# Kernel tuning notes

Measured on AMD Instinct MI355X. Metric: run time of the kernel, lower is better.

## Reference

```python
"""Hybrid bidirectional encoder trunk (DEPTH layers + final RMSNorm) applied with the same weights to two request groups.

Inputs:
  x_prompt (BATCH, SEQ, D_MODEL), x_sample (DEC_BATCH, DEC_SEQ, D_MODEL)
  rel_bias (N_BUCKETS, H_DIFF) shared T5 relative-position bias table, final_norm_g (D_MODEL,)
  per-layer weights stacked with a leading DEPTH axis.
Outputs: (y_prompt (BATCH, SEQ, D_MODEL), y_sample (DEC_BATCH, DEC_SEQ, D_MODEL)).

Layer: x += W_out( sig(g_a) * W_a(DiffAttn(h)) + sig(g_b) * W_b(MLA(h)) ), h = RMSNorm(x)
       x += W_down( silu(conv3(W_up RMSNorm(x))_gate) * conv3(W_up RMSNorm(x))_up )
All q/k/v, latent, rotary-key and gate columns come from one combined input projection.
"""
import math
import jax, jax.numpy as jnp
from jax import lax

D_MODEL = 4096
BATCH = 4
SEQ = 4096
DEPTH = 1
DEC_BATCH = 2
DEC_SEQ = 8192

H_DIFF = D_MODEL // 256
DH_DIFF = 64
V_DIFF = 2 * DH_DIFF
H_MLA = D_MODEL // 256
Q_LORA = 1024
KV_LORA = 512
QK_NOPE = 128
QK_ROPE = 64
V_MLA = 128
ROPE_THETA = 10000.0
N_BUCKETS = 32
MAX_DISTANCE = 128
D_FF = 11008
CONV_WIDTH = 3
Q_BLOCK = 128
EPS = 1e-6

DIFF_Q_COLS = H_DIFF * 2 * DH_DIFF
DIFF_K_COLS = H_DIFF * 2 * DH_DIFF
DIFF_V_COLS = H_DIFF * V_DIFF
MLA_V_COLS = H_MLA * V_MLA
GATE_COLS = 2 * D_MODEL
IN_COLS = DIFF_Q_COLS + DIFF_K_COLS + DIFF_V_COLS + Q_LORA + KV_LORA + QK_ROPE + GATE_COLS
IN_SPLITS = (
    DIFF_Q_COLS,
    DIFF_Q_COLS + DIFF_K_COLS,
    DIFF_Q_COLS + DIFF_K_COLS + DIFF_V_COLS,
    DIFF_Q_COLS + DIFF_K_COLS + DIFF_V_COLS + Q_LORA,
    DIFF_Q_COLS + DIFF_K_COLS + DIFF_V_COLS + Q_LORA + KV_LORA,
    DIFF_Q_COLS + DIFF_K_COLS + DIFF_V_COLS + Q_LORA + KV_LORA + QK_ROPE,
)


def rmsnorm(x, g):
    xf = x.astype(jnp.float32)
    y = xf * lax.rsqrt(jnp.mean(xf * xf, axis=-1, keepdims=True) + EPS) * g.astype(jnp.float32)
    return y.astype(x.dtype)


def t5_bucket(rel):
    nb = N_BUCKETS // 2
    max_exact = nb // 2
    ret = (rel > 0).astype(jnp.int32) * nb
    n = jnp.abs(rel)
    nf = jnp.maximum(n, max_exact).astype(jnp.float32)
    large = max_exact + (jnp.log(nf / max_exact) / math.log(MAX_DISTANCE / max_exact)
                         * (nb - max_exact)).astype(jnp.int32)
    large = jnp.minimum(large, nb - 1)
    return ret + jnp.where(n < max_exact, n, large)


def to_blocks(t):
    b, s = t.shape[0], t.shape[1]
    return t.reshape((b, s // Q_BLOCK, Q_BLOCK) + t.shape[2:]).swapaxes(0, 1)


def from_blocks(t):
    n, b, q = t.shape[0], t.shape[1], t.shape[2]
    return t.swapaxes(0, 1).reshape((b, n * q) + t.shape[3:])


def rope(x, cos, sin):
    xf = x.astype(jnp.float32)
    x1, x2 = jnp.split(xf, 2, axis=-1)
    return jnp.concatenate([x1 * cos - x2 * sin, x1 * sin + x2 * cos], axis=-1).astype(x.dtype)


def diff_attention(q, k, v, lam, rel_bias):
    s_len = k.shape[1]
    scale = DH_DIFF ** -0.5
    kpos = jnp.arange(s_len, dtype=jnp.int32)
    qb = to_blocks(q)
    nblk = qb.shape[0]

    def one(args):
        qi, bi = args
        qpos = bi * Q_BLOCK + jnp.arange(Q_BLOCK, dtype=jnp.int32)
        bias = rel_bias[t5_bucket(kpos[None, :] - qpos[:, None])]
        bias = bias.astype(jnp.float32).transpose(2, 0, 1)
        s = jnp.einsum('bqhcd,bkhcd->bhcqk', qi, k).astype(jnp.float32) * scale
        p = jax.nn.softmax(s + bias[None, :, None], axis=-1)
        a = p[:, :, 0] - lam * p[:, :, 1]
        return jnp.einsum('bhqk,bkhe->bqhe', a.astype(v.dtype), v)

    out = lax.map(one, (qb, jnp.arange(nblk, dtype=jnp.int32)))
    return from_blocks(out)


def mla_attention(q_nope, q_pe, k_nope, k_pe, v):
    scale = (QK_NOPE + QK_ROPE) ** -0.5

    def one(args):
        qn, qp = args
        s = (jnp.einsum('bqhd,bkhd->bhqk', qn, k_nope)
             + jnp.einsum('bqhr,bkr->bhqk', qp, k_pe)).astype(jnp.float32) * scale
        p = jax.nn.softmax(s, axis=-1)
        return jnp.einsum('bhqk,bkhe->bqhe', p.astype(v.dtype), v)

    out = lax.map(one, (to_blocks(q_nope), to_blocks(q_pe)))
    return from_blocks(out)


def depthwise_conv3(h, w, b):
    hp = jnp.pad(h, ((0, 0), (1, 1), (0, 0)))
    return hp[:, :-2] * w[0] + hp[:, 1:-1] * w[1] + hp[:, 2:] * w[2] + b


def encoder_layer(x, layer_idx, rel_bias, rms_attn_g, w_in, lambda_q1, lambda_k1, lambda_q2,
                  lambda_k2, diff_subln_g, mla_q_norm_g, w_mla_q_up, mla_kv_norm_g, w_mla_kv_up,
                  w_branch_a, w_branch_b, w_out, rms_ffn_g, w_ffn_up, conv_w, conv_b, w_ffn_down):
    b, s_len, _ = x.shape
    h = rmsnorm(x, rms_attn_g)
    proj = h @ w_in
    dq, dk, dv, q_lat, kv_lat, k_pe, gates = jnp.split(proj, IN_SPLITS, axis=-1)

    lambda_init = 0.8 - 0.6 * math.exp(-0.3 * layer_idx)
    f32 = jnp.float32
    lam = (jnp.exp(jnp.sum(lambda_q1.astype(f32) * lambda_k1.astype(f32)))
           - jnp.exp(jnp.sum(lambda_q2.astype(f32) * lambda_k2.astype(f32))) + lambda_init)
    a_out = diff_attention(dq.reshape(b, s_len, H_DIFF, 2, DH_DIFF),
                           dk.reshape(b, s_len, H_DIFF, 2, DH_DIFF),
                           dv.reshape(b, s_len, H_DIFF, V_DIFF), lam, rel_bias)
    a_out = rmsnorm(a_out, diff_subln_g) * (1.0 - lambda_init)
    a_out = a_out.astype(x.dtype).reshape(b, s_len, DIFF_V_COLS)

    q = (rmsnorm(q_lat, mla_q_norm_g) @ w_mla_q_up).reshape(b, s_len, H_MLA, QK_NOPE + QK_ROPE)
    q_nope, q_pe = q[..., :QK_NOPE], q[..., QK_NOPE:]
    kv = (rmsnorm(kv_lat, mla_kv_norm_g) @ w_mla_kv_up).reshape(b, s_len, H_MLA, QK_NOPE + V_MLA)
    k_nope, v_mla = kv[..., :QK_NOPE], kv[..., QK_NOPE:]
    pos = jnp.arange(s_len, dtype=jnp.float32)
    inv_freq = ROPE_THETA ** (-jnp.arange(0, QK_ROPE, 2, dtype=jnp.float32) / QK_ROPE)
    ang = pos[:, None] * inv_freq[None, :]
    cos, sin = jnp.cos(ang), jnp.sin(ang)
    q_pe = rope(q_pe, cos[None, :, None, :], sin[None, :, None, :])
    k_pe = rope(k_pe, cos[None], sin[None])
    b_out = mla_attention(q_nope, q_pe, k_nope, k_pe, v_mla).reshape(b, s_len, MLA_V_COLS)

    g_a, g_b = jnp.split(gates, 2, axis=-1)
    merged = jax.nn.sigmoid(g_a) * (a_out @ w_branch_a) + jax.nn.sigmoid(g_b) * (b_out @ w_branch_b)
    x = x + merged @ w_out

    h2 = rmsnorm(x, rms_ffn_g)
    u = depthwise_conv3(h2 @ w_ffn_up, conv_w, conv_b)
    gate, up = jnp.split(u, 2, axis=-1)
    x = x + (jax.nn.silu(gate) * up) @ w_ffn_down
    return x


def setup_inputs(seed: int = 0) -> dict:
    key = jax.random.key(seed)
    ks = jax.random.split(key, 24)
    f32 = jnp.float32
    L = DEPTH

    def nrm(k, shape, fan_in):
        return jax.random.normal(k, shape, f32) * (fan_in ** -0.5)

    def gain(k, shape):
        return 1.0 + 0.02 * jax.random.normal(k, shape, f32)

    return {
        'x_prompt': jax.random.normal(ks[0], (BATCH, SEQ, D_MODEL), f32),
        'x_sample': jax.random.normal(ks[1], (DEC_BATCH, DEC_SEQ, D_MODEL), f32),
        'rel_bias': 0.5 * jax.random.normal(ks[2], (N_BUCKETS, H_DIFF), f32),
        'final_norm_g': gain(ks[3], (D_MODEL,)),
        'rms_attn_g': gain(ks[4], (L, D_MODEL)),
        'w_in': nrm(ks[5], (L, D_MODEL, IN_COLS), D_MODEL),
        'lambda_q1': 0.1 * jax.random.normal(ks[6], (L, DH_DIFF), f32),
        'lambda_k1': 0.1 * jax.random.normal(ks[7], (L, DH_DIFF), f32),
        'lambda_q2': 0.1 * jax.random.normal(ks[8], (L, DH_DIFF), f32),
        'lambda_k2': 0.1 * jax.random.normal(ks[9], (L, DH_DIFF), f32),
        'diff_subln_g': gain(ks[10], (L, V_DIFF)),
        'mla_q_norm_g': gain(ks[11], (L, Q_LORA)),
        'w_mla_q_up': nrm(ks[12], (L, Q_LORA, H_MLA * (QK_NOPE + QK_ROPE)), Q_LORA),
        'mla_kv_norm_g': gain(ks[13], (L, KV_LORA)),
        'w_mla_kv_up': nrm(ks[14], (L, KV_LORA, H_MLA * (QK_NOPE + V_MLA)), KV_LORA),
        'w_branch_a': nrm(ks[15], (L, DIFF_V_COLS, D_MODEL), DIFF_V_COLS),
        'w_branch_b': nrm(ks[16], (L, MLA_V_COLS, D_MODEL), MLA_V_COLS),
        'w_out': nrm(ks[17], (L, D_MODEL, D_MODEL), D_MODEL),
        'rms_ffn_g': gain(ks[18], (L, D_MODEL)),
        'w_ffn_up': nrm(ks[19], (L, D_MODEL, 2 * D_FF), D_MODEL),
        'conv_w': nrm(ks[20], (L, CONV_WIDTH, 2 * D_FF), CONV_WIDTH),
        'conv_b': 0.02 * jax.random.normal(ks[21], (L, 2 * D_FF), f32),
        'w_ffn_down': nrm(ks[22], (L, D_FF, D_MODEL), D_FF),
    }


def reference(x_prompt, x_sample, rel_bias, final_norm_g, rms_attn_g, w_in, lambda_q1, lambda_k1,
              lambda_q2, lambda_k2, diff_subln_g, mla_q_norm_g, w_mla_q_up, mla_kv_norm_g,
              w_mla_kv_up, w_branch_a, w_branch_b, w_out, rms_ffn_g, w_ffn_up, conv_w, conv_b,
              w_ffn_down):
    def trunk(x):
        for l in range(DEPTH):
            x = encoder_layer(x, l, rel_bias, rms_attn_g[l], w_in[l], lambda_q1[l], lambda_k1[l],
                              lambda_q2[l], lambda_k2[l], diff_subln_g[l], mla_q_norm_g[l],
                              w_mla_q_up[l], mla_kv_norm_g[l], w_mla_kv_up[l], w_branch_a[l],
                              w_branch_b[l], w_out[l], rms_ffn_g[l], w_ffn_up[l], conv_w[l],
                              conv_b[l], w_ffn_down[l])
        return rmsnorm(x, final_norm_g)

    y_prompt = trunk(x_prompt)
    y_sample = trunk(x_sample)
    return (y_prompt, y_sample)
```

## Files before the change

kernel.hip:

```cpp
#include <hip/hip_runtime.h>
#include <cstdio>
#include <cstdint>
#include <cmath>

#ifndef I8_IN
#define I8_IN 1
#endif
#ifndef ATT_CINIT
#define ATT_CINIT 1
#endif
constexpr float CS_DIFF = 0.125f * 1.4426950408889634f;
#ifndef CONV_FUSE
#define CONV_FUSE 1
#endif
#ifndef I8_MID
#define I8_MID 1
#endif
#ifndef I8_UP
#define I8_UP 1
#endif
#ifndef FP8_DOWN
#define FP8_DOWN 1
#endif
constexpr float S_WD = 1024.f, S_ACT8 = 8.f;
#ifndef REP_GEMM
#define REP_GEMM 1
#endif
#ifndef REP_DIFF
#define REP_DIFF 1
#endif
#ifndef REP_MLA
#define REP_MLA 1
#endif
#if REP_GEMM == 1
#define REP_LOOP_GEMM
#else
#define REP_LOOP_GEMM _Pragma("unroll 1") for (int rep = 0; rep < REP_GEMM; ++rep)
#endif
#ifndef MK_PER_STEP_LAUNCH
#define MK_PER_STEP_LAUNCH 0
#endif

typedef unsigned short bf16;
typedef short bf16x8 __attribute__((ext_vector_type(8)));
typedef short s16x4 __attribute__((ext_vector_type(4)));
typedef float f32x4 __attribute__((ext_vector_type(4)));
typedef float f32x2 __attribute__((ext_vector_type(2)));
typedef float f32x16 __attribute__((ext_vector_type(16)));
typedef unsigned u32x4 __attribute__((ext_vector_type(4)));
typedef unsigned u32x2 __attribute__((ext_vector_type(2)));
typedef int i32x4 __attribute__((ext_vector_type(4)));
typedef int i32x8 __attribute__((ext_vector_type(8)));
#define LAS __attribute__((address_space(3)))

__device__ __forceinline__ unsigned cvt_pk_bf16(float lo, float hi) { unsigned r; asm volatile("v_cvt_pk_bf16_f32 %0, %1, %2" : "=v"(r) : "v"(lo), "v"(hi)); return r; }
__device__ __forceinline__ float bf_lo(unsigned w) { return __uint_as_float(w << 16); }
__device__ __forceinline__ float bf_hi(unsigned w) { return __uint_as_float(w & 0xffff0000u); }
__device__ __forceinline__ float clamp448(float x) { return __builtin_fminf(__builtin_fmaxf(x, -448.f), 448.f); }
__device__ __forceinline__ unsigned pack4_fp8(float a, float b, float c, float d) { int w = 0; w = __builtin_amdgcn_cvt_pk_fp8_f32(clamp448(a), clamp448(b), w, false); w = __builtin_amdgcn_cvt_pk_fp8_f32(clamp448(c), clamp448(d), w, true); return (unsigned)w; }
__device__ __forceinline__ unsigned pack4_i8(float a, float b, float c, float d) { const int ia = (int)__builtin_rintf(a), ib = (int)__builtin_rintf(b), ic = (int)__builtin_rintf(c), id = (int)__builtin_rintf(d);
    return (unsigned)(ia & 255) | ((unsigned)(ib & 255) << 8) | ((unsigned)(ic & 255) << 16) | ((unsigned)id << 24); }
__device__ __forceinline__ float fast_sigmoid(float x) { return __builtin_amdgcn_rcpf(1.0f + __builtin_amdgcn_exp2f(-1.4426950408889634f * x)); }

__device__ __forceinline__ int lane_id_fresh() { unsigned ones = ~0u; asm volatile("" : "+s"(ones)); return (int)__builtin_amdgcn_mbcnt_hi(ones, __builtin_amdgcn_mbcnt_lo(ones, 0u)); }

constexpr int DM = 4096, NTOK = 32768, TG = 8192, NGRP = 4;
constexpr int NIN = 16128;
constexpr int C_DQ = 0, C_DK = 2048, C_DV = 4096, C_QLAT = 6144, C_KVLAT = 7168, C_GATE = 7680, C_KPE = 15872;
constexpr int DFF = 11008, NUP = 22016, NQ = 3072, NKV = 4096;
constexpr float EPS = 1e-6f;

constexpr size_t MiB = 1u << 20;
constexpr size_t WS_CTL = 0, CTL_ZERO_BYTES = 1 * MiB;
constexpr size_t WS_COS = 1 * MiB, WS_SIN = 2 * MiB, WS_BIAS = 3 * MiB, WS_LAM = 3 * MiB + 32768;
constexpr size_t WS_CSIN = 3 * MiB + 65536, WS_CSUP = 3 * MiB + 131072, WS_RSH = 3 * MiB + 262144;
constexpr size_t WS_CSQ = 3 * MiB + 320 * 1024, WS_CSKV = 3 * MiB + 336 * 1024, WS_CSA = 3 * MiB + 352 * 1024, WS_CSB = 3 * MiB + 368 * 1024, WS_CSO = 3 * MiB + 384 * 1024;
constexpr size_t WS_RSQL = 3 * MiB + 400 * 1024, WS_RSKVL = 3 * MiB + 432 * 1024, WS_RSA = 3 * MiB + 464 * 1024, WS_RSB = 3 * MiB + 496 * 1024, WS_RSM = 3 * MiB + 528 * 1024;
constexpr size_t EB_IN = I8_IN ? 1 : 2, EB_UP = I8_UP ? 1 : 2, EB_MID = I8_MID ? 1 : 2, EB_DN = FP8_DOWN ? 1 : 2;
constexpr size_t WS_WIN = 4 * MiB, WS_WQ = WS_WIN + (size_t)NIN * DM * EB_IN, WS_WKV = WS_WQ + (size_t)NQ * 1024 * EB_MID, WS_WA = WS_WKV + (size_t)NKV * 512 * EB_MID, WS_WB = WS_WA + (size_t)DM * 2048 * EB_MID,
                 WS_WO = WS_WB + (size_t)DM * 2048 * EB_MID, WS_WUP = WS_WO + (size_t)DM * DM * EB_MID, WS_WD = WS_WUP + (size_t)NUP * DM * EB_UP, WS_WEND = WS_WD + (size_t)DM * DFF * EB_DN;
constexpr size_t WS_ACT = (WS_WEND + MiB - 1) / MiB * MiB;
constexpr size_t WS_H = WS_ACT, WS_P = WS_ACT + 64 * MiB, WS_Q = WS_ACT + 316 * MiB, WS_KV = WS_ACT + 364 * MiB, WS_AO = WS_ACT + 428 * MiB, WS_BO = WS_ACT + 460 * MiB, WS_MG = WS_ACT + 492 * MiB, WS_STASH = WS_ACT + 556 * MiB;
constexpr size_t WS_QL8 = WS_ACT + 588 * MiB, WS_KVL8 = WS_ACT + 596 * MiB, WS_AO8 = WS_ACT + 600 * MiB, WS_BO8 = WS_ACT + 616 * MiB, WS_MG8 = WS_ACT + 632 * MiB;
constexpr size_t WS_MIX_END = WS_ACT + 664 * MiB;
static_assert(WS_P + (size_t)TG * NIN * 2 <= WS_Q, "mixer map");
constexpr size_t WS_HF = WS_ACT, WS_Y = WS_HF + (size_t)NTOK * DM * EB_UP, WS_ACTV = WS_Y + (size_t)(NTOK / 64) * 4 * NUP * 2, WS_FFN_END = WS_ACTV + (size_t)NTOK * DFF * EB_DN;
constexpr size_t WS_X1 = ((WS_MIX_END > WS_FFN_END ? WS_MIX_END : WS_FFN_END) + MiB - 1) / MiB * MiB;
constexpr size_t WS_END = WS_X1 + (size_t)NTOK * DM * 2;
constexpr size_t WS_RSHF = 3 * MiB + 576 * 1024;
static_assert(WS_RSM + 32768 <= WS_RSHF && WS_RSHF + (size_t)NTOK * 4 <= 4 * MiB, "scale arrays");

namespace pg8 {
constexpr int BM = 256, BK = 64, HALF = 128, HTB = HALF * BK * 2, STAGE_BYTES = 8 * HTB, NXCD = 8, WGM = 8;
__host__ __device__ __forceinline__ int lds_byte(int r, int c) { const int st = (r >> 4) * 2 + (c >> 5), rr = r & 15, cc = c & 31, ob = rr * 64 + cc * 2; return st * 1024 + (ob ^ (((ob >> 9) & 1) << 5)); }
__host__ __device__ __forceinline__ void stage_rc(int b, int& R, int& C) { const int st = b / 1024, sb = b % 1024, swz = sb ^ (((sb >> 9) & 1) << 5); R = (st >> 1) * 16 + swz / 64; C = (st & 1) * 32 + (swz % 64) / 2; }
__host__ __device__ __forceinline__ int perm32(int rho) { const int n = rho >> 4, i = rho & 15; return 8 * (i >> 2) + 4 * n + (i & 3); }

struct Unit { int pm, pn; };
struct Gemm { const bf16* A; int lda; const bf16* Bt; int M, N, K; };

struct StaticOrder {
    int nM, nN, nwg, G, c;
    __device__ void init(int M, int N, int G_, int c_) { nM = M / BM; nN = N / BM; nwg = nM * nN; G = G_; c = c_; }
    __device__ bool next(int i, Unit& u) const {
        const long L = (long)i * G + c; if (L >= nwg) return false;
        int wgid = (int)L; { const int q = nwg / NXCD, r = nwg % NXCD, xcd = wgid % NXCD, off = wgid / NXCD; wgid = (xcd < r ? xcd * (q + 1) : r * (q + 1) + (xcd - r) * q) + off; }
        const int nig = WGM * nN, gid = wgid / nig, fm = gid * WGM, gsz = (nM - fm) < WGM ? (nM - fm) : WGM;
        u.pm = fm + ((wgid % nig) % gsz); u.pn = (wgid % nig) / gsz; return true;
    }
};

template <int MODE> struct AccSel { typedef f32x4 T; }; template <> struct AccSel<2> { typedef i32x4 T; };
__device__ __forceinline__ f32x4 tof(f32x4 v) { return v; }
__device__ __forceinline__ f32x4 tof(i32x4 v) { return __builtin_convertvector(v, f32x4); }

template <class Epi, int MODE = 0>
__device__ __forceinline__ void gemm_phase(LAS unsigned char* lds, const Gemm g, const StaticOrder& S, const Epi& E, int tid_in) {
    int tid = tid_in; asm volatile("" : "+v"(tid));
    const int wid = __builtin_amdgcn_readfirstlane(tid >> 6), lane = tid & 63, wr = wid >> 2, wc = wid & 3, fr = lane & 15, fq = lane >> 4;
    int K = g.K, lda = g.lda; asm volatile("" : "+s"(K), "+s"(lda));
    const int nt = K / BK;
    unsigned voffA[2], voffB[2];
#pragma unroll
    for (int i = 0; i < 2; ++i) { int R, C; stage_rc(tid * 16 + i * 8192, R, C); const int Rb = (R & ~31) + perm32(R & 31);
        voffA[i] = (unsigned)(R * lda + C) * 2u; voffB[i] = (unsigned)(Rb * K + C) * 2u; }
    const size_t kstep = (size_t)(BK * 2);
    const size_t hstepA = (size_t)HALF * lda * 2, hstepB = (size_t)HALF * K * 2;
    const size_t tstepA = 2 * hstepA, tstepB = 2 * hstepB;
    const unsigned ldsw = (unsigned)wid * 1024u;
    const int aoff = lds_byte(wr * 64 + fr, fq * 8), boff = lds_byte(wc * 32 + fr, fq * 8);
#define PG8_SA(b, h) (((b) * 2 + (h)) * HTB)
#define PG8_SB(b, h) ((4 + (b) * 2 + (h)) * HTB)
#define PG8_STAGE(bufoff, gbase, voff) do { _Pragma("unroll") for (int _i = 0; _i < 2; ++_i) \
        __builtin_amdgcn_global_load_lds((const unsigned*)((const char*)(gbase) + (voff)[_i]), (LAS unsigned*)(lds + (bufoff) + ldsw + _i * 8192), 16, 0, 0); } while (0)
#define PG8_CAT(x, y) __builtin_shufflevector(__builtin_bit_cast(i32x4, x), __builtin_bit_cast(i32x4, y), 0, 1, 2, 3, 4, 5, 6, 7)
#define PG8_LDA(dst, b, h) do { _Pragma("unroll") for (int m = 0; m < 4; ++m) dst[m] = PG8_CAT(*(const LAS bf16x8*)(lds + PG8_SA(b, h) + aoff + m * 2048), *(const LAS bf16x8*)(lds + PG8_SA(b, h) + aoff + m * 2048 + 1024)); } while (0)
#define PG8_LDB(dst, b, h) do { _Pragma("unroll") for (int n = 0; n < 2; ++n) dst[n] = PG8_CAT(*(const LAS bf16x8*)(lds + PG8_SB(b, h) + boff + n * 2048), *(const LAS bf16x8*)(lds + PG8_SB(b, h) + boff + n * 2048 + 1024)); } while (0)
#define PG8_LO4(v) __builtin_shufflevector(v, v, 0, 1, 2, 3)
#define PG8_HI4(v) __builtin_shufflevector(v, v, 4, 5, 6, 7)
#define PG8_LO(v) __builtin_bit_cast(bf16x8, __builtin_shufflevector(v, v, 0, 1, 2, 3))
#define PG8_HI(v) __builtin_bit_cast(bf16x8, __builtin_shufflevector(v, v, 4, 5, 6, 7))
#define PG8_MMA(ai, bj, At, Bt) do { __builtin_amdgcn_s_setprio(1); _Pragma("unroll") for (int m = 0; m < 4; ++m) _Pragma("unroll") for (int n = 0; n < 2; ++n) { \
        if constexpr (F8) asm volatile("v_mfma_f32_16x16x128_f8f6f4 %0, %1, %2, %0" : "+v"(acc[ai][bj][m][n]) : "v"(Bt[n]), "v"(At[m]));   \
        else if constexpr (MODE == 2) { acc[ai][bj][m][n] = __builtin_amdgcn_mfma_i32_16x16x64_i8(PG8_LO4(Bt[n]), PG8_LO4(At[m]), acc[ai][bj][m][n], 0, 0, 0); \
               acc[ai][bj][m][n] = __builtin_amdgcn_mfma_i32_16x16x64_i8(PG8_HI4(Bt[n]), PG8_HI4(At[m]), acc[ai][bj][m][n], 0, 0, 0); } \
        else { acc[ai][bj][m][n] = __builtin_amdgcn_mfma_f32_16x16x32_bf16(PG8_LO(Bt[n]), PG8_LO(At[m]), acc[ai][bj][m][n], 0, 0, 0); \
               acc[ai][bj][m][n] = __builtin_amdgcn_mfma_f32_16x16x32_bf16(PG8_HI(Bt[n]), PG8_HI(At[m]), acc[ai][bj][m][n], 0, 0, 0); } } __builtin_amdgcn_s_setprio(0); } while (0)
#define PG8_WAIT_V(n) asm volatile("s_waitcnt vmcnt(" #n ")" ::: "memory")
#define PG8_WAIT_L(n) asm volatile("s_waitcnt lgkmcnt(" #n ")" ::: "memory")
#define PG8_BAR __builtin_amdgcn_s_barrier()
#define PG8_SCHED __builtin_amdgcn_sched_barrier(0)
    Unit cur, nxt; int ui = 0;
    if (!S.next(0, cur)) return;
    constexpr bool F8 = (MODE == 1); typedef typename AccSel<MODE>::T AccT; AccT acc[2][2][4][2];
#pragma unroll
    for (int a = 0; a < 2; ++a)
#pragma unroll
        for (int b = 0; b < 2; ++b)
#pragma unroll
            for (int m = 0; m < 4; ++m)
#pragma unroll
                for (int n = 0; n < 2; ++n) acc[a][b][m][n] = AccT{};
    i32x8 At[4], B0[2], B1[2];
    const char* cA = (const char*)g.A + (size_t)cur.pm * tstepA; const char* cB = (const char*)g.Bt + (size_t)cur.pn * tstepB;
    PG8_STAGE(PG8_SB(0, 0), cB, voffB); PG8_STAGE(PG8_SB(0, 1), cB + hstepB, voffB); PG8_STAGE(PG8_SA(0, 0), cA, voffA); PG8_STAGE(PG8_SA(0, 1), cA + hstepA, voffA);
    if (wr == 1) PG8_BAR;
    PG8_WAIT_V(2); PG8_BAR;
    PG8_STAGE(PG8_SB(1, 0), cB + kstep, voffB); PG8_STAGE(PG8_SA(1, 0), cA + kstep, voffA); PG8_STAGE(PG8_SB(1, 1), cB + hstepB + kstep, voffB);
    PG8_WAIT_V(6); PG8_BAR;
    for (;;) {
        const bool has_next = S.next(ui + 1, nxt);
        const char* nA = has_next ? (const char*)g.A + (size_t)nxt.pm * tstepA : cA; const char* nB = has_next ? (const char*)g.Bt + (size_t)nxt.pn * tstepB : cB;
        for (int t = 0; t < nt; t += 2) {
            const bool last = (t == nt - 2);
            const char* a1 = cA + (size_t)(t + 1) * kstep;
            const char* a2 = last ? nA : cA + (size_t)(t + 2) * kstep; const char* b2 = last ? nB : cB + (size_t)(t + 2) * kstep;
            const char* a3 = a2 + kstep; const char* b3 = b2 + kstep;
            PG8_LDB(B0, 0, 0); PG8_LDB(B1, 0, 1); PG8_SCHED; PG8_LDA(At, 0, 0); PG8_STAGE(PG8_SA(1, 1), a1 + hstepA, voffA);
            PG8_WAIT_V(8); PG8_WAIT_L(0); PG8_BAR; PG8_MMA(0, 0, At, B0); PG8_MMA(0, 1, At, B1); PG8_BAR; PG8_SCHED;
            PG8_LDA(At, 0, 1); PG8_STAGE(PG8_SB(0, 0), b2, voffB); PG8_STAGE(PG8_SB(0, 1), b2 + hstepB, voffB); PG8_STAGE(PG8_SA(0, 0), a2, voffA);
            PG8_WAIT_V(8); PG8_WAIT_L(0); PG8_BAR; PG8_MMA(1, 0, At, B0); PG8_MMA(1, 1, At, B1); PG8_BAR; PG8_SCHED;
            PG8_LDB(B0, 1, 0); PG8_LDB(B1, 1, 1); PG8_SCHED; PG8_LDA(At, 1, 0); PG8_STAGE(PG8_SA(0, 1), a2 + hstepA, voffA);
            PG8_WAIT_V(8); PG8_WAIT_L(0); PG8_BAR; PG8_MMA(0, 0, At, B0); PG8_MMA(0, 1, At, B1); PG8_BAR; PG8_SCHED;
            PG8_LDA(At, 1, 1); PG8_STAGE(PG8_SB(1, 0), b3, voffB); PG8_STAGE(PG8_SB(1, 1), b3 + hstepB, voffB); PG8_STAGE(PG8_SA(1, 0), a3, voffA);
            PG8_WAIT_V(8); PG8_WAIT_L(0); PG8_BAR; PG8_MMA(1, 0, At, B0); PG8_MMA(1, 1, At, B1); PG8_BAR; PG8_SCHED;
        }
        if (wr == 0) PG8_BAR;
        if constexpr (F8) asm volatile("s_nop 15\n\ts_nop 15" ::: "memory");
        { int l3_ = lane_id_fresh(); asm volatile("" : "+v"(l3_)); E(acc, cur, wr, wc, l3_ & 15, l3_ >> 4); }
        if (!has_next) break;
#pragma unroll
        for (int a = 0; a < 2; ++a)
#pragma unroll
            for (int b = 0; b < 2; ++b)
#pragma unroll
                for (int m = 0; m < 4; ++m)
#pragma unroll
                    for (int n = 0; n < 2; ++n) acc[a][b][m][n] = AccT{};
        cur = nxt; cA = nA; cB = nB; ++ui;
        if (wr == 1) PG8_BAR;
    }
    PG8_WAIT_V(0);
    PG8_BAR;
#undef PG8_SA
#undef PG8_SB
#undef PG8_STAGE
#undef PG8_LDA
#undef PG8_LDB
#undef PG8_MMA
#undef PG8_CAT
#undef PG8_LO
#undef PG8_LO4
#undef PG8_HI4
#undef PG8_HI
#undef PG8_WAIT_V
#undef PG8_WAIT_L
#undef PG8_BAR
#undef PG8_SCHED
}

template <bool SC, size_t RSOFF = 0, size_t CSOFF = 0> struct EpiStoreT {
    bf16* O; int ldc; int sig_lo, sig_hi; float scale; const unsigned char* wsb;
    template <class AccT> __device__ __forceinline__ void operator()(const AccT (&acc)[2][2][4][2], const Unit& u, int wr, int wc, int fr, int fq) const {
        const bool sig = (u.pn >= sig_lo && u.pn < sig_hi);
        const int row0 = u.pm * BM + wr * 64 + fr, col0 = u.pn * BM + wc * 32 + 8 * fq;
        const float* rs = (const float*)(wsb + RSOFF); const float* cs = (const float*)(wsb + CSOFF);
        const float tsc = (u.pn < 8) ? scale : 1.f;
        f32x4 cv[2][2];
#pragma unroll
        for (int bj = 0; bj < 2; ++bj) { if constexpr (SC) { cv[bj][0] = *(const f32x4*)(cs + col0 + bj * HALF) * tsc; cv[bj][1] = *(const f32x4*)(cs + col0 + bj * HALF + 4) * tsc; } else { cv[bj][0] = (f32x4){tsc, tsc, tsc, tsc}; cv[bj][1] = cv[bj][0]; } }
#pragma unroll
        for (int ai = 0; ai < 2; ++ai)
#pragma unroll
            for (int m = 0; m < 4; ++m) { bf16* rowp = O + (size_t)(row0 + ai * HALF + m * 16) * ldc + col0; float rsv = 1.f; if constexpr (SC) rsv = rs[row0 + ai * HALF + m * 16];
#pragma unroll
                for (int bj = 0; bj < 2; ++bj) { f32x4 v0 = tof(acc[ai][bj][m][0]) * (cv[bj][0] * rsv), v1 = tof(acc[ai][bj][m][1]) * (cv[bj][1] * rsv);
                    if (sig) {
#pragma unroll
                        for (int j = 0; j < 4; ++j) { v0[j] = fast_sigmoid(v0[j]); v1[j] = fast_sigmoid(v1[j]); } }
                    u32x4 w; w.x = cvt_pk_bf16(v0[0], v0[1]); w.y = cvt_pk_bf16(v0[2], v0[3]); w.z = cvt_pk_bf16(v1[0], v1[1]); w.w = cvt_pk_bf16(v1[2], v1[3]);
                    *(u32x4*)(rowp + bj * HALF) = w; }
                asm volatile("" ::: "memory"); }
    }
};
template <bool SC> struct EpiQT {
    bf16* O; int ldc; const unsigned char* wsb; int posmask;
    template <class AccT> __device__ __forceinline__ void operator()(const AccT (&acc)[2][2][4][2], const Unit& u, int wr, int wc, int fr, int fq) const {
        const bool rope = (u.pn >= 8);
        const int row0 = u.pm * BM + wr * 64 + fr, col0 = u.pn * BM + wc * 32 + 8 * fq;
        const float* cosT = (const float*)(wsb + WS_COS); const float* sinT = (const float*)(wsb + WS_SIN); const float* rs = (const float*)(wsb + WS_RSQL); const float* cs = (const float*)(wsb + WS_CSQ);
        f32x4 cv[2][2];
#pragma unroll
        for (int bj = 0; bj < 2; ++bj) { if constexpr (SC) { cv[bj][0] = *(const f32x4*)(cs + col0 + bj * HALF); cv[bj][1] = *(const f32x4*)(cs + col0 + bj * HALF + 4); } else { cv[bj][0] = (f32x4){1.f, 1.f, 1.f, 1.f}; cv[bj][1] = cv[bj][0]; } }
#pragma unroll
        for (int ai = 0; ai < 2; ++ai)
#pragma unroll
            for (int m = 0; m < 4; ++m) { const int row = row0 + ai * HALF + m * 16; bf16* rowp = O + (size_t)row * ldc + col0; const int pos = row & posmask; float rsv = 1.f; if constexpr (SC) rsv = rs[row];
#pragma unroll
                for (int bj = 0; bj < 2; ++bj) { f32x4 v0 = tof(acc[ai][bj][m][0]) * (cv[bj][0] * rsv), v1 = tof(acc[ai][bj][m][1]) * (cv[bj][1] * rsv);
                    if (rope) { const int i0 = (((col0 + bj * HALF) & 63) >> 1);
                        const f32x4 c = *(const f32x4*)(cosT + (size_t)pos * 32 + i0), s = *(const f32x4*)(sinT + (size_t)pos * 32 + i0);
                        f32x4 a, b;
                        a[0] = v0[0] * c[0] - v0[1] * s[0]; a[1] = v0[0] * s[0] + v0[1] * c[0]; a[2] = v0[2] * c[1] - v0[3] * s[1]; a[3] = v0[2] * s[1] + v0[3] * c[1];
                        b[0] = v1[0] * c[2] - v1[1] * s[2]; b[1] = v1[0] * s[2] + v1[1] * c[2]; b[2] = v1[2] * c[3] - v1[3] * s[3]; b[3] = v1[2] * s[3] + v1[3] * c[3];
                        v0 = a; v1 = b; }
                    u32x4 w; w.x = cvt_pk_bf16(v0[0], v0[1]); w.y = cvt_pk_bf16(v0[2], v0[3]); w.z = cvt_pk_bf16(v1[0], v1[1]); w.w = cvt_pk_bf16(v1[2], v1[3]);
                    *(u32x4*)(rowp + bj * HALF) = w; } }
    }
};
template <bool SC> struct EpiGateAT {
    bf16* part; int ldp; const bf16* gate; int ldg; const unsigned char* wsb;
    template <class AccT> __device__ __forceinline__ void operator()(const AccT (&acc)[2][2][4][2], const Unit& u, int wr, int wc, int fr, int fq) const {
        const int row0 = u.pm * BM + wr * 64 + fr, col0 = u.pn * BM + wc * 32 + 8 * fq;
        const float* rs = (const float*)(wsb + WS_RSA); const float* cs = (const float*)(wsb + WS_CSA);
        f32x4 cv[2][2];
#pragma unroll
        for (int bj = 0; bj < 2; ++bj) { if constexpr (SC) { cv[bj][0] = *(const f32x4*)(cs + col0 + bj * HALF); cv[bj][1] = *(const f32x4*)(cs + col0 + bj * HALF + 4); } else { cv[bj][0] = (f32x4){1.f, 1.f, 1.f, 1.f}; cv[bj][1] = cv[bj][0]; } }
#pragma unroll
        for (int ai = 0; ai < 2; ++ai) {
            u32x4 gw[4][2]; float rsv[4];
#pragma unroll
            for (int m = 0; m < 4; ++m) { const size_t row = (size_t)(row0 + ai * HALF + m * 16); rsv[m] = 1.f; if constexpr (SC) rsv[m] = rs[row];
#pragma unroll
                for (int bj = 0; bj < 2; ++bj) gw[m][bj] = *(const u32x4*)(gate + row * ldg + col0 + bj * HALF); }
#pragma unroll
            for (int m = 0; m < 4; ++m) { const size_t row = (size_t)(row0 + ai * HALF + m * 16);
#pragma unroll
                for (int bj = 0; bj < 2; ++bj) { const f32x4 v0 = tof(acc[ai][bj][m][0]) * (cv[bj][0] * rsv[m]), v1 = tof(acc[ai][bj][m][1]) * (cv[bj][1] * rsv[m]); const u32x4 g = gw[m][bj];
                    u32x4 w; w.x = cvt_pk_bf16(v0[0] * bf_lo(g.x), v0[1] * bf_hi(g.x)); w.y = cvt_pk_bf16(v0[2] * bf_lo(g.y), v0[3] * bf_hi(g.y)); w.z = cvt_pk_bf16(v1[0] * bf_lo(g.z), v1[1] * bf_hi(g.z)); w.w = cvt_pk_bf16(v1[2] * bf_lo(g.w), v1[3] * bf_hi(g.w));
                    *(u32x4*)(part + row * ldp + col0 + bj * HALF) = w; } }
            asm volatile("" ::: "memory");
        }
    }
};
template <bool SC> struct EpiGateBT {
    const bf16* part; int ldp; const bf16* gate; int ldg; bf16* O; int ldc; const unsigned char* wsb;
    template <class AccT> __device__ __forceinline__ void operator()(const AccT (&acc)[2][2][4][2], const Unit& u, int wr, int wc, int fr, int fq) const {
        const int row0 = u.pm * BM + wr * 64 + fr, col0 = u.pn * BM + wc * 32 + 8 * fq;
        const float* rs = (const float*)(wsb + WS_RSB); const float* cs = (const float*)(wsb + WS_CSB);
        f32x4 cv[2][2];
#pragma unroll
        for (int bj = 0; bj < 2; ++bj) { if constexpr (SC) { cv[bj][0] = *(const f32x4*)(cs + col0 + bj * HALF); cv[bj][1] = *(const f32x4*)(cs + col0 + bj * HALF + 4); } else { cv[bj][0] = (f32x4){1.f, 1.f, 1.f, 1.f}; cv[bj][1] = cv[bj][0]; } }
#pragma unroll
        for (int ai = 0; ai < 2; ++ai) {
            u32x4 gw[4][2], pw[4][2]; float rsv[4];
#pragma unroll
            for (int m = 0; m < 4; ++m) { const size_t row = (size_t)(row0 + ai * HALF + m * 16); rsv[m] = 1.f; if constexpr (SC) rsv[m] = rs[row];
#pragma unroll
                for (int bj = 0; bj < 2; ++bj) { gw[m][bj] = *(const u32x4*)(gate + row * ldg + col0 + bj * HALF); pw[m][bj] = *(const u32x4*)(part + row * ldp + col0 + bj * HALF); } }
#pragma unroll
            for (int m = 0; m < 4; ++m) { const size_t row = (size_t)(row0 + ai * HALF + m * 16);
#pragma unroll
                for (int bj = 0; bj < 2; ++bj) { const f32x4 v0 = tof(acc[ai][bj][m][0]) * (cv[bj][0] * rsv[m]), v1 = tof(acc[ai][bj][m][1]) * (cv[bj][1] * rsv[m]); const u32x4 g = gw[m][bj], p = pw[m][bj];
                    u32x4 w; w.x = cvt_pk_bf16(bf_lo(p.x) + v0[0] * bf_lo(g.x), bf_hi(p.x) + v0[1] * bf_hi(g.x)); w.y = cvt_pk_bf16(bf_lo(p.y) + v0[2] * bf_lo(g.y), bf_hi(p.y) + v0[3] * bf_hi(g.y));
                    w.z = cvt_pk_bf16(bf_lo(p.z) + v1[0] * bf_lo(g.z), bf_hi(p.z) + v1[1] * bf_hi(g.z)); w.w = cvt_pk_bf16(bf_lo(p.w) + v1[2] * bf_lo(g.w), bf_hi(p.w) + v1[3] * bf_hi(g.w));
                    *(u32x4*)(O + row * ldc + col0 + bj * HALF) = w; } }
            asm volatile("" ::: "memory");
        }
    }
};
template <bool SC, bool SRCB> struct EpiResT {
    const void* src; bf16* dst; int ld; float scale; const unsigned char* wsb;
    template <class AccT> __device__ __forceinline__ void operator()(const AccT (&acc)[2][2][4][2], const Unit& u, int wr, int wc, int fr, int fq) const {
        const int row0 = u.pm * BM + wr * 64 + fr, col0 = u.pn * BM + wc * 32 + 8 * fq;
        const float* rs = (const float*)(wsb + WS_RSM); const float* cs = (const float*)(wsb + WS_CSO);
        f32x4 cv[2][2];
#pragma unroll
        for (int bj = 0; bj < 2; ++bj) { if constexpr (SC) { cv[bj][0] = *(const f32x4*)(cs + col0 + bj * HALF); cv[bj][1] = *(const f32x4*)(cs + col0 + bj * HALF + 4); } else { cv[bj][0] = (f32x4){scale, scale, scale, scale}; cv[bj][1] = cv[bj][0]; } }
#pragma unroll
        for (int ai = 0; ai < 2; ++ai)
#pragma unroll
            for (int mh = 0; mh < 2; ++mh) {
                f32x4 sv[2][2][2]; float rsv[2];
#pragma unroll
                for (int mm = 0; mm < 2; ++mm) { const int m = 2 * mh + mm; const size_t off = (size_t)(row0 + ai * HALF + m * 16) * ld + col0; rsv[mm] = 1.f; if constexpr (SC) rsv[mm] = rs[row0 + ai * HALF + m * 16];
#pragma unroll
                    for (int bj = 0; bj < 2; ++bj) {
                        if constexpr (SRCB) { const u32x4 w = *(const u32x4*)((const bf16*)src + off + bj * HALF); sv[mm][bj][0] = (f32x4){bf_lo(w.x), bf_hi(w.x), bf_lo(w.y), bf_hi(w.y)}; sv[mm][bj][1] = (f32x4){bf_lo(w.z), bf_hi(w.z), bf_lo(w.w), bf_hi(w.w)}; }
                        else { const float* sp = (const float*)src + off + bj * HALF; sv[mm][bj][0] = *(const f32x4*)sp; sv[mm][bj][1] = *(const f32x4*)(sp + 4); } } }
#pragma unroll
                for (int mm = 0; mm < 2; ++mm) { const int m = 2 * mh + mm; const size_t off = (size_t)(row0 + ai * HALF + m * 16) * ld + col0;
#pragma unroll
                    for (int bj = 0; bj < 2; ++bj) { const f32x4 o0 = sv[mm][bj][0] + tof(acc[ai][bj][m][0]) * (cv[bj][0] * rsv[mm]), o1 = sv[mm][bj][1] + tof(acc[ai][bj][m][1]) * (cv[bj][1] * rsv[mm]);
                        u32x4 w; w.x = cvt_pk_bf16(o0[0], o0[1]); w.y = cvt_pk_bf16(o0[2], o0[3]); w.z = cvt_pk_bf16(o1[0], o1[1]); w.w = cvt_pk_bf16(o1[2], o1[3]); *(u32x4*)(dst + off + bj * HALF) = w; } }
                asm volatile("" ::: "memory");
            }
    }
};

__device__ __forceinline__ float dpp_from_prev_lane(float v) { return __builtin_bit_cast(float, __builtin_amdgcn_update_dpp(0, __builtin_bit_cast(int, v), 0x121, 0xF, 0xF, false)); }
__device__ __forceinline__ float dpp_from_next_lane(float v) { return __builtin_bit_cast(float, __builtin_amdgcn_update_dpp(0, __builtin_bit_cast(int, v), 0x12F, 0xF, 0xF, false)); }
struct EpiConv {
    unsigned char* act; bf16* yb; const float* cw; const float* cb; const unsigned char* wsb; float oscale;
    template <class AccT> __device__ __forceinline__ void operator()(const AccT (&acc)[2][2][4][2], const Unit& u, int wr, int wc, int fr, int fq) const {
        const float* rs = (const float*)(wsb + WS_RSHF); const float* cs = (const float*)(wsb + WS_CSUP);
#pragma unroll
        for (int n = 0; n < 2; ++n) {
            const int ch0 = wc * 32 + 8 * fq + 4 * n, cg = u.pn * 128 + ch0, colg = u.pn * BM + ch0;
            const f32x4 csg = *(const f32x4*)(cs + colg), csu = *(const f32x4*)(cs + colg + HALF), bg = *(const f32x4*)(cb + cg), bu = *(const f32x4*)(cb + DFF + cg);
            f32x4 wg[3], wu[3];
#pragma unroll
            for (int t = 0; t < 3; ++t) { wg[t] = *(const f32x4*)(cw + t * NUP + cg); wu[t] = *(const f32x4*)(cw + t * NUP + DFF + cg); }
#pragma unroll
            for (int ai = 0; ai < 2; ++ai) {
                const int rowb = u.pm * BM + ai * HALF + wr * 64;
                f32x4 yg[4], yu[4];
#pragma unroll
                for (int m = 0; m < 4; ++m) { const float rsv = rs[rowb + 16 * m + fr]; yg[m] = tof(acc[ai][0][m][n]) * (csg * rsv); yu[m] = tof(acc[ai][1][m][n]) * (csu * rsv); }
                if (fr < 2 || fr >= 14) { const bool lo = fr < 2; bf16* yr = yb + ((size_t)(rowb >> 6) * 4 + (lo ? fr : fr - 12)) * NUP + colg;
                    const f32x4 a0 = lo ? yg[0] : yg[3], b0 = lo ? yu[0] : yu[3];
                    u32x2 w; w.x = cvt_pk_bf16(a0[0], a0[1]); w.y = cvt_pk_bf16(a0[2], a0[3]); *(u32x2*)yr = w;
                    w.x = cvt_pk_bf16(b0[0], b0[1]); w.y = cvt_pk_bf16(b0[2], b0[3]); *(u32x2*)(yr + HALF) = w; }
#pragma unroll
                for (int m = 0; m < 4; ++m) {
                    float o[4];
#pragma unroll
                    for (int e = 0; e < 4; ++e) {
                        const float gc = yg[m][e], uc = yu[m][e];
                        const float gsp = (m > 0 && fr == 15) ? yg[m > 0 ? m - 1 : 0][e] : gc, usp = (m > 0 && fr == 15) ? yu[m > 0 ? m - 1 : 0][e] : uc;
                        const float gsn = (m < 3 && fr == 0) ? yg[m < 3 ? m + 1 : 3][e] : gc, usn = (m < 3 && fr == 0) ? yu[m < 3 ? m + 1 : 3][e] : uc;
                        const float gp = dpp_from_prev_lane(gsp), up = dpp_from_prev_lane(usp), gn = dpp_from_next_lane(gsn), un = dpp_from_next_lane(usn);
                        const float ug = wg[0][e] * gp + wg[1][e] * gc + wg[2][e] * gn + bg[e];
                        const float uu = wu[0][e] * up + wu[1][e] * uc + wu[2][e] * un + bu[e];
                        o[e] = ug * fast_sigmoid(ug) * uu * oscale; }
                    const bool edge = (m == 0 && fr == 0) || (m == 3 && fr == 15);
                    if (!edge) { const size_t row = (size_t)(rowb + 16 * m + fr);
                        if (FP8_DOWN) *(unsigned*)(act + row * DFF + cg) = pack4_fp8(o[0], o[1], o[2], o[3]);
                        else { u32x2 w; w.x = cvt_pk_bf16(o[0], o[1]); w.y = cvt_pk_bf16(o[2], o[3]); *(u32x2*)((bf16*)act + row * DFF + cg) = w; } }
                }
                asm volatile("" ::: "memory");
            }
        }
    }
};
}

namespace att {
constexpr int OFF_V = 0, SHM_V = 16384, OFF_K = 32768, KROW = 144  , SHM_KP = 64 * KROW, OFF_WS = 32768 + 2 * 3 * SHM_KP, OFF_TBL = OFF_WS + 2048, OFF_QR = OFF_TBL + 1056, LDS_END = OFF_QR + 256 * KROW;
#define SBAR() __builtin_amdgcn_sched_barrier(0)
__device__ __forceinline__ int crow(int r, int hi) { return (r & 3) + 8 * (r >> 2) + 4 * hi; }
__device__ __forceinline__ int kswz(int row, int colB) { return row * KROW + colB; }
__device__ __forceinline__ int v_st(int k, int c) { const int kk = (k & ~0xC) | ((k & 4) << 1) | ((k & 8) >> 1); return ((kk >> 3) * 4 + (c >> 5)) * 512 + ((kk & 7) * 32 + (c & 31)) * 2; }
__device__ __forceinline__ int v_rd_base(int lane) { return ((lane & 3) << 3) | (((lane >> 2) & 3) << 6) | (((lane >> 4) & 1) << 5) | (((lane >> 5) & 1) << 8); }
constexpr int v_rd_off(int d0, int ks, int half) { return d0 * 512 + ks * 4096 + half * 2048; }
template <int OFF> __device__ __forceinline__ s16x4 tr_read(int vb) { s16x4 r; asm volatile("ds_read_b64_tr_b16 %0, %1 offset:%2" : "=&v"(r) : "v"(vb), "i"(OFF) : "memory"); return r; }
template <int D0> __device__ __forceinline__ void pv_one(f32x16& od, int vb, bf16x8 pa0, bf16x8 pa1, bf16x8 pa2, bf16x8 pa3) {
    const s16x4 l0 = tr_read<v_rd_off(D0, 0, 0)>(vb), h0 = tr_read<v_rd_off(D0, 0, 1)>(vb), l1 = tr_read<v_rd_off(D0, 1, 0)>(vb), h1 = tr_read<v_rd_off(D0, 1, 1)>(vb);
    const s16x4 l2 = tr_read<v_rd_off(D0, 2, 0)>(vb), h2 = tr_read<v_rd_off(D0, 2, 1)>(vb), l3 = tr_read<v_rd_off(D0, 3, 0)>(vb), h3 = tr_read<v_rd_off(D0, 3, 1)>(vb);
    asm volatile("s_waitcnt lgkmcnt(0)" ::: "memory"); SBAR();
#define PK(L, H) (bf16x8){L[0], L[1], L[2], L[3], H[0], H[1], H[2], H[3]}
    od = __builtin_amdgcn_mfma_f32_32x32x16_bf16(pa0, PK(l0, h0), od, 0, 0, 0);
    od = __builtin_amdgcn_mfma_f32_32x32x16_bf16(pa1, PK(l1, h1), od, 0, 0, 0);
    od = __builtin_amdgcn_mfma_f32_32x32x16_bf16(pa2, PK(l2, h2), od, 0, 0, 0);
    od = __builtin_amdgcn_mfma_f32_32x32x16_bf16(pa3, PK(l3, h3), od, 0, 0, 0);
#undef PK
}
__device__ __forceinline__ void pv_d0(f32x16* o, int vb, bf16x8 pa0, bf16x8 pa1, bf16x8 pa2, bf16x8 pa3) {
    pv_one<0>(o[0], vb, pa0, pa1, pa2, pa3); pv_one<1>(o[1], vb, pa0, pa1, pa2, pa3); pv_one<2>(o[2], vb, pa0, pa1, pa2, pa3); pv_one<3>(o[3], vb, pa0, pa1, pa2, pa3);
}
__device__ __forceinline__ float fma_s(float a, float s_uniform, float c) { float d; asm("v_fma_f32 %0, %1, %2, %3" : "=v"(d) : "v"(a), "s"(s_uniform), "v"(c)); return d; }
constexpr float THR2 = 8.0f * 1.4426950408889634f;
template <bool BIAS>
__device__ __forceinline__ void partialSM(f32x16& p0, f32x16& p1, float& m_reg, float& mn, float& alpha, float Cs, bool near, float bconst, int relbase, int hi, const LAS float* tbl) {
    float pmax;
    if (BIAS && near) {
#pragma unroll
        for (int r = 0; r < 16; ++r) { const int k = relbase + crow(r, hi);
            const int i0 = min(max(k, 0), 256), i1 = min(max(k + 32, 0), 256);
            p0[r] = fma_s(p0[r], Cs, tbl[i0]); p1[r] = fma_s(p1[r], Cs, tbl[i1]); }
        pmax = p0[0];
#pragma unroll
        for (int r = 1; r < 16; ++r) pmax = fmaxf(pmax, p0[r]);
#pragma unroll
        for (int r = 0; r < 16; ++r) pmax = fmaxf(pmax, p1[r]);
        { auto rr = __builtin_amdgcn_permlane32_swap(__float_as_uint(pmax), __float_as_uint(pmax), false, false); pmax = fmaxf(__uint_as_float(rr[0]), __uint_as_float(rr[1])); }
        if (__builtin_expect(__all(pmax - m_reg <= THR2), 1)) { mn = m_reg; alpha = 1.f; }
        else { mn = fmaxf(m_reg, pmax); alpha = __builtin_amdgcn_exp2f(m_reg - mn); m_reg = mn; }
#pragma unroll
        for (int r = 0; r < 16; ++r) { p0[r] = p0[r] - mn; p1[r] = p1[r] - mn; }
    } else {
        pmax = p0[0];
#pragma unroll
        for (int r = 1; r < 16; ++r) pmax = fmaxf(pmax, p0[r]);
#pragma unroll
        for (int r = 0; r < 16; ++r) pmax = fmaxf(pmax, p1[r]);
        { auto rr = __builtin_amdgcn_permlane32_swap(__float_as_uint(pmax), __float_as_uint(pmax), false, false); pmax = fmaxf(__uint_as_float(rr[0]), __uint_as_float(rr[1])); }
        pmax = fmaf(pmax, Cs, bconst);
        if (__builtin_expect(__all(pmax - m_reg <= THR2), 1)) { mn = m_reg; alpha = 1.f; }
        else { mn = fmaxf(m_reg, pmax); alpha = __builtin_amdgcn_exp2f(m_reg - mn); m_reg = mn; }
        const float off = bconst - mn;
#pragma unroll
        for (int r = 0; r < 16; ++r) { p0[r] = fma_s(p0[r], Cs, off); p1[r] = fma_s(p1[r], Cs, off); }
    }
#pragma unroll
    for (int r = 0; r < 16; ++r) p0[r] = __builtin_amdgcn_exp2f(p0[r]);
}
__device__ __forceinline__ void partialSM_ci(f32x16& p0, f32x16& p1, float& m_reg, float& alpha, f32x16& csp, bool first, bool near, float bcur, int relbase, int hi, const LAS float* tbl) {
    if (near) {
#pragma unroll
        for (int r = 0; r < 16; ++r) { const int k = relbase + crow(r, hi); const int i0 = min(max(k, 0), 256), i1 = min(max(k + 32, 0), 256);
            p0[r] += tbl[i0] - bcur; p1[r] += tbl[i1] - bcur; }
    }
    float pmax = p0[0];
#pragma unroll
    for (int r = 1; r < 16; ++r) pmax = fmaxf(pmax, p0[r]);
#pragma unroll
    for (int r = 0; r < 16; ++r) pmax = fmaxf(pmax, p1[r]);
    { auto rr = __builtin_amdgcn_permlane32_swap(__float_as_uint(pmax), __float_as_uint(pmax), false, false); pmax = fmaxf(__uint_as_float(rr[0]), __uint_as_float(rr[1])); }
    if (__builtin_expect(!first && __all(pmax <= THR2), 1)) { alpha = 1.f; }
    else { const float d = first ? pmax : fmaxf(pmax, 0.f); alpha = __builtin_amdgcn_exp2f(-d); m_reg += d;
#pragma unroll
        for (int r = 0; r < 16; ++r) { p0[r] -= d; p1[r] -= d; csp[r] -= d; } }
#pragma unroll
    for (int r = 0; r < 16; ++r) p0[r] = __builtin_amdgcn_exp2f(p0[r]);
}
__device__ __forceinline__ void finishSM(f32x16& p0, f32x16& p1, float alpha, float& l_reg, bf16x8& pa0, bf16x8& pa1, bf16x8& pa2, bf16x8& pa3) {
#pragma unroll
    for (int r = 0; r < 16; ++r) p1[r] = __builtin_amdgcn_exp2f(p1[r]);
    float ps = 0;
#pragma unroll
    for (int r = 0; r < 16; ++r) ps += p0[r];
#pragma unroll
    for (int r = 0; r < 16; ++r) ps += p1[r];
    { auto rr = __builtin_amdgcn_permlane32_swap(__float_as_uint(ps), __float_as_uint(ps), false, false); ps = __uint_as_float(rr[0]) + __uint_as_float(rr[1]); }
    l_reg = l_reg * alpha + ps;
#define PK4(P, BASE, OUT) do { unsigned a0 = cvt_pk_bf16(P[BASE + 0], P[BASE + 1]), a1 = cvt_pk_bf16(P[BASE + 2], P[BASE + 3]);   \
    unsigned b0 = cvt_pk_bf16(P[BASE + 4], P[BASE + 5]), b1 = cvt_pk_bf16(P[BASE + 6], P[BASE + 7]);                              \
    auto r0 = __builtin_amdgcn_permlane32_swap(a0, b0, false, false); auto r1 = __builtin_amdgcn_permlane32_swap(a1, b1, false, false); \
    u32x4 w = {r0[0], r1[0], r0[1], r1[1]}; OUT = *reinterpret_cast<bf16x8*>(&w); } while (0)
    PK4(p0, 0, pa0); PK4(p0, 8, pa1); PK4(p1, 0, pa2); PK4(p1, 8, pa3);
#undef PK4
}
template <int NP>
__device__ __forceinline__ void qkt(f32x16& p0, f32x16& p1, const LAS char* Ks, const bf16x8* qr, const LAS char* qrl, int r32, int hi, const f32x16& cinit) {
    p0 = cinit; p1 = cinit;
#pragma unroll
    for (int p = 0; p < NP; ++p)
#pragma unroll
        for (int d0 = 0; d0 < 4; ++d0) { const int cb = d0 * 32 + hi * 16;
            bf16x8 b0 = *(const LAS bf16x8*)(Ks + p * SHM_KP + kswz(r32, cb));
            bf16x8 b1 = *(const LAS bf16x8*)(Ks + p * SHM_KP + kswz(32 + r32, cb));
            const bf16x8 qf = (NP == 3 && p == 2) ? *(const LAS bf16x8*)(qrl + d0 * 32) : qr[p * 4 + d0];
            p0 = __builtin_amdgcn_mfma_f32_32x32x16_bf16(b0, qf, p0, 0, 0, 0);
            p1 = __builtin_amdgcn_mfma_f32_32x32x16_bf16(b1, qf, p1, 0, 0, 0); }
}
struct Ptrs { const bf16* q[3]; const bf16* k[3]; const bf16* v; };
struct StrDiff { static constexpr int LDQ = NIN, LDK = NIN, LDK2 = NIN, LDV = NIN; };
struct StrMla { static constexpr int LDQ = NQ, LDK = NKV, LDK2 = NIN, LDV = NKV; };
template <int NP, bool BIAS, int SDEPTH, class STR>
__device__ __forceinline__ void attn_body(const Ptrs& P, int seq, int qpos0, float Cs, LAS char* lds, f32x16 (&o)[4], int tid_in) {
    int tid = tid_in; asm volatile("" : "+v"(tid));
    const int wid = __builtin_amdgcn_readfirstlane(tid >> 6), lane = tid & 63, r32 = lane & 31, hi = lane >> 5;
    LAS char* V_lds = lds + OFF_V; LAS char* K_lds = lds + OFF_K;
    LAS float* wsl = (LAS float*)(lds + OFF_WS) + wid * 64; LAS float* li_l = wsl; LAS float* al_l = wsl + 32;
    const LAS float* tbl = (const LAS float*)(lds + OFF_TBL);
    constexpr int KB = NP * SHM_KP;
    constexpr bool CI = BIAS && (ATT_CINIT != 0);
    float m_reg = CI ? 0.f : -1e30f, l_reg = 0;
#pragma unroll
    for (int d = 0; d < 4; ++d) o[d] = f32x16{};
    constexpr int NPR = (NP == 3) ? 2 : NP;
    bf16x8 qr[NPR * 4];
#pragma unroll
    for (int p = 0; p < NPR; ++p)
#pragma unroll
        for (int d0 = 0; d0 < 4; ++d0) qr[p * 4 + d0] = *reinterpret_cast<const bf16x8*>(P.q[p] + (long)(wid * 32 + r32) * STR::LDQ + hi * 8 + d0 * 16);
    LAS char* qrl = lds + OFF_QR + (wid * 32 + r32) * KROW + hi * 16;
    if constexpr (NP == 3) {
#pragma unroll
        for (int d0 = 0; d0 < 4; ++d0) *(LAS bf16x8*)(qrl + d0 * 32) = *reinterpret_cast<const bf16x8*>(P.q[2] + (long)(wid * 32 + r32) * STR::LDQ + hi * 8 + d0 * 16);
    }
    const int kr = tid >> 3, kc = tid & 7, kst = kswz(kr, kc * 16);
    const int sr = tid >> 4, sc = (tid & 15) * 8, vst0 = v_st(sr, sc), vst1 = v_st(32 + sr, sc);
    const int vb0 = (int)(uintptr_t)V_lds + v_rd_base(lane);
    const int qlo = qpos0 + wid * 32;
    const float bL = BIAS ? tbl[0] : 0.f, bR = BIAS ? tbl[256] : 0.f;
    f32x16 csp = f32x16{}; float bcur = bL;
    if constexpr (CI) {
#pragma unroll
        for (int r = 0; r < 16; ++r) csp[r] = bL; }
    struct { bf16x8 vs0, vs1, ks[NP]; } st_[SDEPTH];
#define SLOAD(i, k0) do { st_[i].vs0 = *reinterpret_cast<const bf16x8*>(P.v + (long)((k0) + sr) * STR::LDV + sc); st_[i].vs1 = *reinterpret_cast<const bf16x8*>(P.v + (long)((k0) + 32 + sr) * STR::LDV + sc); \
    _Pragma("unroll") for (int p_ = 0; p_ < NP; ++p_) st_[i].ks[p_] = *reinterpret_cast<const bf16x8*>(P.k[p_] + (long)((k0) + kr) * (p_ == 2 ? STR::LDK2 : STR::LDK) + kc * 8); } while (0)
#define SWRITE(b, i) do { *(LAS bf16x8*)(V_lds + (b) * SHM_V + vst0) = st_[i].vs0; *(LAS bf16x8*)(V_lds + (b) * SHM_V + vst1) = st_[i].vs1; \
    _Pragma("unroll") for (int p_ = 0; p_ < NP; ++p_) *(LAS bf16x8*)(K_lds + (b) * KB + p_ * SHM_KP + kst) = st_[i].ks[p_]; } while (0)
#define SWAIT() do { if constexpr (SDEPTH == 2) { if constexpr (NP == 1) asm volatile("s_waitcnt vmcnt(3)" ::: "memory"); else asm volatile("s_waitcnt vmcnt(5)" ::: "memory"); } else asm volatile("s_waitcnt vmcnt(0)" ::: "memory"); } while (0)
#define RESC(a) do { if (__any((a) < 1.f)) { if (hi == 0) al_l[r32] = (a); asm volatile("s_waitcnt lgkmcnt(0)" ::: "memory"); \
    _Pragma("unroll") for (int d = 0; d < 4; ++d) _Pragma("unroll") for (int r = 0; r < 16; ++r) o[d][r] *= al_l[crow(r, hi)]; } } while (0)
#define TILEB(j, nearv, bcv, rbv) const int _rh##j = (j) * 64 + 63 - qlo, _rl##j = (j) * 64 - (qlo + 31); \
    const bool nearv = BIAS && (_rh##j > -128) && (_rl##j < 128); const float bcv = (_rh##j <= -128) ? bL : bR; const int rbv = (j) * 64 - (qlo + r32) + 128
#define CLS(nearv, bcv) do { if constexpr (CI) { if (!(nearv) && (bcv) != bcur) { const float _dl = (bcv) - bcur; _Pragma("unroll") for (int r = 0; r < 16; ++r) csp[r] += _dl; bcur = (bcv); } } } while (0)
#define PSM(P0, P1, MN, AL, first, nearv, bcv, rbv) do { if constexpr (CI) { partialSM_ci(P0, P1, m_reg, AL, csp, first, nearv, bcur, rbv, hi, tbl); MN = 0.f; } \
        else partialSM<BIAS>(P0, P1, m_reg, MN, AL, Cs, nearv, bcv, rbv, hi, tbl); } while (0)
    f32x16 pA0, pA1, pB0, pB1; float mnA, mnB, alA, alB; bf16x8 pa0, pa1, pa2, pa3; const int NT = seq / 64;
    constexpr int SE = 0, SO = SDEPTH - 1;
    SLOAD(SE, 0); asm volatile("s_waitcnt vmcnt(0)" ::: "memory"); SWRITE(0, SE); __syncthreads();
    { const int jj = 0; TILEB(jj, nr, bc, rb); CLS(nr, bc); qkt<NP>(pA0, pA1, K_lds, qr, qrl, r32, hi, csp); PSM(pA0, pA1, mnA, alA, true, nr, bc, rb); }
    SLOAD(SO, 64); if constexpr (SDEPTH == 2) { if (2 < NT) SLOAD(SE, 128); }
    SWAIT(); SWRITE(1, SO); __syncthreads();
    for (int j = 1; j + 1 < NT; j += 2) {
        TILEB(j, nrB, bcB, rbB); CLS(nrB, bcB);
        SBAR(); qkt<NP>(pB0, pB1, K_lds + KB, qr, qrl, r32, hi, csp);
        finishSM(pA0, pA1, alA, l_reg, pa0, pa1, pa2, pa3); SBAR();
        SLOAD(SO, (j + SDEPTH) * 64); SBAR();
        pv_d0(o, vb0, pa0, pa1, pa2, pa3);
        PSM(pB0, pB1, mnB, alB, false, nrB, bcB, rbB);
        __syncthreads(); SWAIT(); SWRITE(0, SE);
        RESC(alB); __syncthreads();
        const int j1 = j + 1; TILEB(j1, nrA, bcA, rbA); CLS(nrA, bcA);
        SBAR(); qkt<NP>(pA0, pA1, K_lds, qr, qrl, r32, hi, csp);
        finishSM(pB0, pB1, alB, l_reg, pa0, pa1, pa2, pa3); SBAR();
        if (SDEPTH == 1 || j + 3 < NT) SLOAD(SE, (j + 1 + SDEPTH) * 64); SBAR();
        pv_d0(o, vb0 + SHM_V, pa0, pa1, pa2, pa3);
        PSM(pA0, pA1, mnA, alA, false, nrA, bcA, rbA);
        __syncthreads(); SWAIT(); SWRITE(1, SO);
        RESC(alA); __syncthreads();
    }
    const int jl = NT - 1; TILEB(jl, nrL, bcL, rbL); CLS(nrL, bcL);
    SBAR(); qkt<NP>(pB0, pB1, K_lds + KB, qr, qrl, r32, hi, csp);
    finishSM(pA0, pA1, alA, l_reg, pa0, pa1, pa2, pa3); SBAR();
    pv_d0(o, vb0, pa0, pa1, pa2, pa3);
    PSM(pB0, pB1, mnB, alB, false, nrL, bcL, rbL);
    __syncthreads(); RESC(alB);
    finishSM(pB0, pB1, alB, l_reg, pa0, pa1, pa2, pa3); SBAR();
    pv_d0(o, vb0 + SHM_V, pa0, pa1, pa2, pa3);
    if (hi == 0) li_l[r32] = l_reg; asm volatile("s_waitcnt lgkmcnt(0)" ::: "memory");
#pragma unroll
    for (int r = 0; r < 16; ++r) { const float rl = __builtin_amdgcn_rcpf(li_l[crow(r, hi)]);
#pragma unroll
        for (int d = 0; d < 4; ++d) o[d][r] *= rl; }
    __syncthreads();
#undef SLOAD
#undef SWRITE
#undef SWAIT
#undef RESC
#undef TILEB
#undef CLS
#undef PSM
}
}

constexpr int NWAVES = 8;
constexpr int CW_BAR = 4096;
constexpr int RING_BYTES = 131072, MISC_OFF = RING_BYTES + 320, LDS_BYTES = 147456;
static_assert(att::LDS_END <= RING_BYTES, "attention LDS");

#define XB_TMO      128
#define XB_XCNT(j)  (256  + 64 * (j))
#define XB_XSUB(j)  (1280 + 64 * (j))
#define XB_XGEN(j)  (2304 + 64 * (j))
#define XB_TOP      3328
#define XB_TOPGEN   3392
#define XCD_BAR_WORDS 3456
#define XB_SPIN_CAP (1u << 21)
__device__ __forceinline__ unsigned xb_ld(unsigned* p)              { return __hip_atomic_load(p, __ATOMIC_RELAXED, __HIP_MEMORY_SCOPE_AGENT); }
__device__ __forceinline__ unsigned xb_add(unsigned* p, unsigned v) { return __hip_atomic_fetch_add(p, v, __ATOMIC_RELAXED, __HIP_MEMORY_SCOPE_AGENT); }
__device__ __forceinline__ unsigned xb_xcc_id() { return (unsigned)__builtin_amdgcn_s_getreg((3 << 11) | 20) & 0xFu; }
#define XB_SPIN(cond, bar) do { unsigned _sp = 0; while (cond) { __builtin_amdgcn_s_sleep(1); \
    if ((++_sp & 255u) == 0u) { if (xb_ld(&(bar)[XB_TMO])) break; if (_sp > XB_SPIN_CAP) { atomicAdd(&(bar)[XB_TMO], 1u); break; } } } } while (0)
struct XcdBarrier { unsigned* bar; unsigned x; volatile LAS unsigned* st; };
__device__ __forceinline__ XcdBarrier xcd_barrier_post(unsigned* bar, volatile LAS unsigned* st, bool leader) {
    XcdBarrier b; b.bar = bar; b.x = xb_xcc_id(); b.st = st;
    if (leader) (void)xb_add(&bar[XB_XCNT(b.x)], 1u);
    return b;
}
__device__ __forceinline__ void xcd_barrier_complete(unsigned* bar, unsigned x, unsigned& nloc, unsigned& nx) {
    const unsigned G = gridDim.x * gridDim.y * gridDim.z;
    unsigned sum, cnt, mine, sp = 0u;
    for (;;) {
        sum = 0u; cnt = 0u; mine = 0u;
#pragma unroll
        for (unsigned j = 0; j < 16; ++j) { const unsigned c = xb_ld(&bar[XB_XCNT(j)]); sum += c; cnt += (c > 0u) ? 1u : 0u; mine = (j == x) ? c : mine; }
        if (sum == G) break;
        __builtin_amdgcn_s_sleep(1);
        if ((++sp & 255u) == 0u) { if (xb_ld(&bar[XB_TMO])) break; if (sp > XB_SPIN_CAP) { atomicAdd(&bar[XB_TMO], 1u); break; } }
    }
    nloc = mine > 0u ? mine : 1u; nx = cnt > 0u ? cnt : 1u;
}
__device__ __forceinline__ void xcd_barrier(const XcdBarrier& b, bool leader) {
    asm volatile("s_waitcnt vmcnt(0)" ::: "memory");
    __syncthreads();
    if (leader) {
        unsigned* bar = b.bar;
        __builtin_amdgcn_s_waitcnt(0);
        unsigned nloc = b.st[0], nx = b.st[1];
        if (nloc == 0u) { xcd_barrier_complete(bar, b.x, nloc, nx); b.st[0] = nloc; b.st[1] = nx; }
        const unsigned old = xb_add(&bar[XB_XSUB(b.x)], 1u);
        const unsigned gen = old / nloc;
        if (old + 1u == (gen + 1u) * nloc) {
            __builtin_amdgcn_fence(__ATOMIC_RELEASE, "agent");
            asm volatile("s_waitcnt vmcnt(0)" ::: "memory");
            const unsigned og = xb_add(&bar[XB_TOP], 1u);
            const unsigned tg = og / nx;
            if (og + 1u == (tg + 1u) * nx) xb_add(&bar[XB_TOPGEN], 1u);
            else XB_SPIN(xb_ld(&bar[XB_TOPGEN]) == tg, bar);
            __builtin_amdgcn_fence(__ATOMIC_ACQUIRE, "agent");
            xb_add(&bar[XB_XGEN(b.x)], 1u);
            asm volatile("s_waitcnt vmcnt(0)" ::: "memory");
        } else {
            XB_SPIN(xb_ld(&bar[XB_XGEN(b.x)]) == gen, bar);
            __builtin_amdgcn_fence(__ATOMIC_ACQUIRE, "agent");
            asm volatile("s_waitcnt vmcnt(0)" ::: "memory");
        }
    }
    __syncthreads();
}

#define LDS_WAIT() asm volatile("s_waitcnt lgkmcnt(0)" ::: "memory")
template <int X> __device__ __forceinline__ float swz_xor(float v) { return __int_as_float(__builtin_amdgcn_ds_swizzle(__float_as_int(v), (X << 10) | 0x1f)); }
__device__ __forceinline__ float half_sum(float v) { v += swz_xor<1>(v); v += swz_xor<2>(v); v += swz_xor<4>(v); v += swz_xor<8>(v); v += swz_xor<16>(v); return v; }
__device__ __forceinline__ float wave_max(float v) {
    v = __builtin_fmaxf(v, swz_xor<1>(v)); v = __builtin_fmaxf(v, swz_xor<2>(v)); v = __builtin_fmaxf(v, swz_xor<4>(v)); v = __builtin_fmaxf(v, swz_xor<8>(v)); v = __builtin_fmaxf(v, swz_xor<16>(v));
    auto rr = __builtin_amdgcn_permlane32_swap(__float_as_uint(v), __float_as_uint(v), false, false);
    return __builtin_fmaxf(__uint_as_float(rr[0]), __uint_as_float(rr[1]));
}
__device__ __forceinline__ float wave_sum(float v) {
    v = half_sum(v);
    auto rr = __builtin_amdgcn_permlane32_swap(__float_as_uint(v), __float_as_uint(v), false, false);
    return __uint_as_float(rr[0]) + __uint_as_float(rr[1]);
}

constexpr int NWAVES_ = 8;
template <int MODE, class SrcFn>
__device__ __forceinline__ void convert_strip(const float* W, int K, int N, unsigned char* WT, float* cs, int n0, float fscale, LAS float* lmax, int wave, int lane, SrcFn src) {
    const int rg = lane >> 3, cq = lane & 7, nchunk = K >> 7;
    int sc[4];
#pragma unroll
    for (int j = 0; j < 4; ++j) sc[j] = src(n0 + 4 * cq + j);
    const bool contig = __all(sc[0] >= 0 && (sc[0] & 3) == 0 && sc[1] == sc[0] + 1 && sc[2] == sc[0] + 2 && sc[3] == sc[0] + 3);
    auto ldrow = [&](int row) -> f32x4 {
        if (contig) return *(const f32x4*)(W + (size_t)row * N + sc[0]);
        f32x4 v;
#pragma unroll
        for (int j = 0; j < 4; ++j) v[j] = sc[j] >= 0 ? W[(size_t)row * N + sc[j]] : 0.f;
        return v; };
    f32x4 inv = (f32x4){fscale, fscale, fscale, fscale};
    if constexpr (MODE == 2) {
        f32x4 mx = (f32x4){0.f, 0.f, 0.f, 0.f};
        for (int c = wave; c < nchunk; c += NWAVES_) { f32x4 v[16];
#pragma unroll
            for (int i = 0; i < 16; ++i) v[i] = ldrow(c * 128 + 16 * rg + i);
#pragma unroll
            for (int i = 0; i < 16; ++i)
#pragma unroll
                for (int j = 0; j < 4; ++j) mx[j] = __builtin_fmaxf(mx[j], __builtin_fabsf(v[i][j])); }
#pragma unroll
        for (int j = 0; j < 4; ++j) { float m = mx[j]; m = __builtin_fmaxf(m, swz_xor<8>(m)); m = __builtin_fmaxf(m, swz_xor<16>(m));
            auto rr = __builtin_amdgcn_permlane32_swap(__float_as_uint(m), __float_as_uint(m), false, false); mx[j] = __builtin_fmaxf(__uint_as_float(rr[0]), __uint_as_float(rr[1])); }
        __syncthreads();
        if (lane < 8) *(LAS f32x4*)(lmax + wave * 32 + 4 * lane) = mx;
        __syncthreads();
        f32x4 cm = *(const LAS f32x4*)(lmax + 4 * cq);
#pragma unroll
        for (int w = 1; w < NWAVES_; ++w) { const f32x4 o = *(const LAS f32x4*)(lmax + w * 32 + 4 * cq);
#pragma unroll
            for (int j = 0; j < 4; ++j) cm[j] = __builtin_fmaxf(cm[j], o[j]); }
#pragma unroll
        for (int j = 0; j < 4; ++j) inv[j] = cm[j] > 0.f ? 127.f / cm[j] : 0.f;
        if (wave == 0 && lane < 8) *(f32x4*)(cs + n0 + 4 * lane) = cm * (1.f / 127.f);
    }
    constexpr int EB = (MODE == 0) ? 2 : 1; const size_t rowb = (size_t)K * EB;
    for (int c = wave; c < nchunk; c += NWAVES_) { f32x4 v[16];
#pragma unroll
        for (int i = 0; i < 16; ++i) v[i] = ldrow(c * 128 + 16 * rg + i) * inv;
#pragma unroll
        for (int j = 0; j < 4; ++j) { unsigned char* dst = WT + (size_t)(n0 + 4 * cq + j) * rowb + (size_t)(c * 128 + 16 * rg) * EB;
            if constexpr (MODE == 2) { u32x4 o; o.x = pack4_i8(v[0][j], v[1][j], v[2][j], v[3][j]); o.y = pack4_i8(v[4][j], v[5][j], v[6][j], v[7][j]); o.z = pack4_i8(v[8][j], v[9][j], v[10][j], v[11][j]); o.w = pack4_i8(v[12][j], v[13][j], v[14][j], v[15][j]); *(u32x4*)dst = o; }
            else if constexpr (MODE == 1) { u32x4 o; o.x = pack4_fp8(v[0][j], v[1][j], v[2][j], v[3][j]); o.y = pack4_fp8(v[4][j], v[5][j], v[6][j], v[7][j]); o.z = pack4_fp8(v[8][j], v[9][j], v[10][j], v[11][j]); o.w = pack4_fp8(v[12][j], v[13][j], v[14][j], v[15][j]); *(u32x4*)dst = o; }
            else { u32x4 o; o.x = cvt_pk_bf16(v[0][j], v[1][j]); o.y = cvt_pk_bf16(v[2][j], v[3][j]); o.z = cvt_pk_bf16(v[4][j], v[5][j]); o.w = cvt_pk_bf16(v[6][j], v[7][j]); *(u32x4*)dst = o;
                   o.x = cvt_pk_bf16(v[8][j], v[9][j]); o.y = cvt_pk_bf16(v[10][j], v[11][j]); o.z = cvt_pk_bf16(v[12][j], v[13][j]); o.w = cvt_pk_bf16(v[14][j], v[15][j]); *(u32x4*)(dst + 16) = o; } }
    }
}
__device__ __forceinline__ int t5_bucket(int rel) {
    const int ret = rel > 0 ? 16 : 0; const int n = rel < 0 ? -rel : rel;
    if (n < 8) return ret + n;
    int large = 2 + (31 - __builtin_clz((unsigned)(n * n)));
    large = large < 15 ? large : 15;
    return ret + large;
}
__device__ __forceinline__ void sincos_f32arg(float ang, float& c, float& s) {
    const double a = (double)ang; const double kq = __builtin_rint(a * 0.63661977236758134);
    double r = __builtin_fma(-kq, 1.5707963267948966, a); r = __builtin_fma(-kq, 6.123233995736766e-17, r);
    const int q = ((int)kq) & 3; const double r2 = r * r;
    const double sp = r * (1.0 + r2 * (-1.0 / 6 + r2 * (1.0 / 120 + r2 * (-1.0 / 5040 + r2 * (1.0 / 362880 + r2 * (-1.0 / 39916800))))));
    const double cp = 1.0 + r2 * (-0.5 + r2 * (1.0 / 24 + r2 * (-1.0 / 720 + r2 * (1.0 / 40320 + r2 * (-1.0 / 3628800 + r2 * (1.0 / 479001600))))));
    const double sv = (q == 0) ? sp : (q == 1) ? cp : (q == 2) ? -sp : -cp;
    const double cv = (q == 0) ? cp : (q == 1) ? -sp : (q == 2) ? -cp : sp;
    c = (float)cv; s = (float)sv;
}

struct Args { const float* in[23]; float* out; unsigned char* ws; float invf[32]; int lo, hi; };
typedef const __attribute__((address_space(4))) Args* ArgsP;

enum { I_XP = 0, I_XS, I_RELB, I_FNG, I_RAG, I_WIN, I_LQ1, I_LK1, I_LQ2, I_LK2, I_SUBG, I_QNG, I_WQUP, I_KVNG, I_WKVUP, I_WA, I_WB, I_WO, I_RFG, I_WUP, I_CW, I_CB, I_WD };

#define P_WINT ((bf16*)(ws + WS_WIN))
#define P_WQT ((bf16*)(ws + WS_WQ))
#define P_WKVT ((bf16*)(ws + WS_WKV))
#define P_WAT ((bf16*)(ws + WS_WA))
#define P_WBT ((bf16*)(ws + WS_WB))
#define P_WOT ((bf16*)(ws + WS_WO))
#define P_WUPT ((bf16*)(ws + WS_WUP))
#define P_WDT ((bf16*)(ws + WS_WD))
#define P_COS ((float*)(ws + WS_COS))
#define P_SIN ((float*)(ws + WS_SIN))
#define P_BIAS2 ((float*)(ws + WS_BIAS))
#define P_LAM ((float*)(ws + WS_LAM))
#define P_CSIN ((float*)(ws + WS_CSIN))
#define P_CSUP ((float*)(ws + WS_CSUP))
#define P_RSH ((float*)(ws + WS_RSH))
#define P_QL8 ((unsigned char*)(ws + WS_QL8))
#define P_KVL8 ((unsigned char*)(ws + WS_KVL8))
#define P_AO8 ((unsigned char*)(ws + WS_AO8))
#define P_BO8 ((unsigned char*)(ws + WS_BO8))
#define P_MG8 ((unsigned char*)(ws + WS_MG8))
#define P_X1 ((bf16*)(ws + WS_X1))
#define P_H ((bf16*)(ws + WS_H))
#define P_HF ((unsigned char*)(ws + WS_HF))
#define P_RSHF ((float*)(ws + WS_RSHF))
#define P_P ((bf16*)(ws + WS_P))
#define P_Q ((bf16*)(ws + WS_Q))
#define P_KV ((bf16*)(ws + WS_KV))
#define P_AO ((bf16*)(ws + WS_AO))
#define P_BO ((bf16*)(ws + WS_BO))
#define P_MG ((bf16*)(ws + WS_MG))
#define P_STASH ((float*)(ws + WS_STASH))
#define P_Y ((bf16*)(ws + WS_Y))
#define P_ACT ((bf16*)(ws + WS_ACTV))
#define XG() ((g < 2) ? A->in[I_XP] + (size_t)g * TG * DM : A->in[I_XS] + (size_t)(g - 2) * TG * DM)
#define OG() (A->out + (size_t)g * TG * DM)
constexpr int NSTEP_PER_GROUP = I8_MID ? 9 : 7, NSTEPS = NGRP * NSTEP_PER_GROUP + 5;

__global__ void __launch_bounds__(NWAVES * 64, 2) enc_fwd(Args args) {
    extern __shared__ __attribute__((aligned(16))) unsigned char lds[];
    LAS unsigned char* ldsL = (LAS unsigned char*)lds;
    volatile LAS unsigned* MISC = (volatile LAS unsigned*)(ldsL + MISC_OFF);
    const int wave = __builtin_amdgcn_readfirstlane((int)threadIdx.x >> 6);
    const int G = gridDim.x; const int bx = blockIdx.x; const int vcu0 = (G % 8 == 0) ? (bx % 8) * (G / 8) + bx / 8 : bx;
    unsigned char* ws = args.ws;
    unsigned* ctl = (unsigned*)(ws + WS_CTL);
    { const int tid0 = wave * 64 + lane_id_fresh(); for (int u = tid0; u < (LDS_BYTES - RING_BYTES) / 4; u += NWAVES * 64) ((LAS unsigned*)(ldsL + RING_BYTES))[u] = 0u; }
    __syncthreads();
    XcdBarrier bar; bar.bar = ctl + CW_BAR; bar.x = 0; bar.st = nullptr;
#if !MK_PER_STEP_LAUNCH
    bar = xcd_barrier_post(ctl + CW_BAR, MISC + 8, (wave * 64 + lane_id_fresh()) == 0);
#endif
    const int lo = args.lo, hi = args.hi;
    int step = 0;
#ifndef EN_MASK
#define EN_MASK 0xFFFFFF
#endif
#define EN(k) (((EN_MASK) >> (k)) & 1)
#define RUN() (step >= lo && step < hi)
#define LOCAL_TID() ArgsP A = (ArgsP)__builtin_amdgcn_kernarg_segment_ptr(); asm volatile("" : "+s"(A)); unsigned char* const ws = A->ws; (void)ws; int lane_ = lane_id_fresh(); asm volatile("" : "+v"(lane_)); const int lane = lane_; const int tid = wave * 64 + lane; (void)tid; int gw = gw0, vcu = vcu0; asm volatile("" : "+s"(gw), "+s"(vcu)); (void)gw; (void)vcu
#if MK_PER_STEP_LAUNCH
#define SEAM() do { ++step; } while (0)
#else
#define SEAM() do { if (RUN() && step + 1 < hi) xcd_barrier(bar, (wave * 64 + lane_id_fresh()) == 0); ++step; } while (0)
#endif
    const int gw0 = vcu0 * NWAVES + wave, NGW = G * NWAVES;

    if (RUN() && EN(0)) { LOCAL_TID();
        LAS float* lmax = (LAS float*)ldsL;
        auto ident = [](int n) -> int { return n; };
        auto srcIn = [](int n) -> int { if (n < C_GATE) return n; if (n < C_KPE) return n + 64; if (n < C_KPE + 64) { const int j = n - C_KPE; return 7680 + ((j & 1) ? 32 + (j >> 1) : (j >> 1)); } return -1; };
        auto srcQ = [](int n) -> int { if (n < 2048) return (n >> 7) * 192 + (n & 127); const int j = n - 2048, hh = j >> 6, jj = j & 63; return hh * 192 + 128 + ((jj & 1) ? 32 + (jj >> 1) : (jj >> 1)); };
        auto srcUp = [](int n) -> int { return CONV_FUSE ? ((n & 128) ? DFF : 0) + (n >> 8) * 128 + (n & 127) : n; };
        constexpr int T0 = DM / 32, T1 = T0 + NIN / 32, T2 = T1 + NUP / 32, T3 = T2 + DM / 32, T4 = T3 + DM / 32, T5 = T4 + DM / 32, T6 = T5 + NQ / 32, T7 = T6 + NKV / 32;
        for (int s = vcu; s < T7; s += G) {
            if (s < T0) { const int n0 = 32 * s;
                if (FP8_DOWN) convert_strip<1>(A->in[I_WD], DFF, DM, (unsigned char*)P_WDT, nullptr, n0, S_WD, lmax, wave, lane, ident); else convert_strip<0>(A->in[I_WD], DFF, DM, (unsigned char*)P_WDT, nullptr, n0, 1.f, lmax, wave, lane, ident); }
            else if (s < T1) { const int n0 = 32 * (s - T0);
                if (I8_IN) convert_strip<2>(A->in[I_WIN], DM, 15936, (unsigned char*)P_WINT, P_CSIN, n0, 1.f, lmax, wave, lane, srcIn); else convert_strip<0>(A->in[I_WIN], DM, 15936, (unsigned char*)P_WINT, nullptr, n0, 1.f, lmax, wave, lane, srcIn); }
            else if (s < T2) { const int n0 = 32 * (s - T1);
                if (I8_UP) convert_strip<2>(A->in[I_WUP], DM, NUP, (unsigned char*)P_WUPT, P_CSUP, n0, 1.f, lmax, wave, lane, srcUp); else convert_strip<0>(A->in[I_WUP], DM, NUP, (unsigned char*)P_WUPT, nullptr, n0, 1.f, lmax, wave, lane, srcUp); }
            else if (s < T3) { const int n0 = 32 * (s - T2);
                if (I8_MID) convert_strip<2>(A->in[I_WO], DM, DM, (unsigned char*)P_WOT, (float*)(ws + WS_CSO), n0, 1.f, lmax, wave, lane, ident); else convert_strip<0>(A->in[I_WO], DM, DM, (unsigned char*)P_WOT, nullptr, n0, 1.f, lmax, wave, lane, ident); }
            else if (s < T4) { const int n0 = 32 * (s - T3);
                if (I8_MID) convert_strip<2>(A->in[I_WA], 2048, DM, (unsigned char*)P_WAT, (float*)(ws + WS_CSA), n0, 1.f, lmax, wave, lane, ident); else convert_strip<0>(A->in[I_WA], 2048, DM, (unsigned char*)P_WAT, nullptr, n0, 1.f, lmax, wave, lane, ident); }
            else if (s < T5) { const int n0 = 32 * (s - T4);
                if (I8_MID) convert_strip<2>(A->in[I_WB], 2048, DM, (unsigned char*)P_WBT, (float*)(ws + WS_CSB), n0, 1.f, lmax, wave, lane, ident); else convert_strip<0>(A->in[I_WB], 2048, DM, (unsigned char*)P_WBT, nullptr, n0, 1.f, lmax, wave, lane, ident); }
            else if (s < T6) { const int n0 = 32 * (s - T5);
                if (I8_MID) convert_strip<2>(A->in[I_WQUP], 1024, NQ, (unsigned char*)P_WQT, (float*)(ws + WS_CSQ), n0, 1.f, lmax, wave, lane, srcQ); else convert_strip<0>(A->in[I_WQUP], 1024, NQ, (unsigned char*)P_WQT, nullptr, n0, 1.f, lmax, wave, lane, srcQ); }
            else { const int n0 = 32 * (s - T6);
                if (I8_MID) convert_strip<2>(A->in[I_WKVUP], 512, NKV, (unsigned char*)P_WKVT, (float*)(ws + WS_CSKV), n0, 1.f, lmax, wave, lane, ident); else convert_strip<0>(A->in[I_WKVUP], 512, NKV, (unsigned char*)P_WKVT, nullptr, n0, 1.f, lmax, wave, lane, ident); }
        }
        for (int i = bx * (NWAVES * 64) + tid; i < 8192 * 32; i += G * NWAVES * 64) { const int pos = i >> 5, k = i & 31; float c, s; sincos_f32arg((float)pos * A->invf[k], c, s); P_COS[i] = c; P_SIN[i] = s; }
        if (bx == 0) {
            for (int i = tid; i < 16 * 257; i += NWAVES * 64) { const int h = i / 257, j = i % 257; P_BIAS2[h * 260 + j] = A->in[I_RELB][t5_bucket(j - 128) * 16 + h] * 1.4426950408889634f; }
            if (wave == 0) { const float a = wave_sum(A->in[I_LQ1][lane] * A->in[I_LK1][lane]), b = wave_sum(A->in[I_LQ2][lane] * A->in[I_LK2][lane]);
                if (lane == 0) P_LAM[0] = expf(a) - expf(b) + 0.2f; }
        }
    }

    for (int g = 0; g < NGRP; ++g) {
        const int seqlen = (g < 2) ? 4096 : 8192, posmask = seqlen - 1;

        if (RUN() && EN(1)) { LOCAL_TID();
            const float* gv = A->in[I_RAG];
            for (int m = gw; m < TG; m += NGW) {
                const f32x4* xr = (const f32x4*)(XG() + (size_t)m * DM) + lane; f32x4 v[16]; float s = 0.f;
#pragma unroll
                for (int j = 0; j < 16; ++j) { v[j] = xr[64 * j]; s += (v[j].x * v[j].x + v[j].y * v[j].y) + (v[j].z * v[j].z + v[j].w * v[j].w); }
                const float rstd = 1.0f / sqrtf(wave_sum(s) * (1.f / DM) + EPS);
                if (I8_IN) { float mx = 0.f;
#pragma unroll
                    for (int j = 0; j < 16; ++j) { const f32x4 gg = ((const f32x4*)gv)[64 * j + lane]; v[j] = v[j] * rstd * gg; mx = __builtin_fmaxf(__builtin_fmaxf(mx, __builtin_fmaxf(__builtin_fabsf(v[j].x), __builtin_fabsf(v[j].y))), __builtin_fmaxf(__builtin_fabsf(v[j].z), __builtin_fabsf(v[j].w))); }
                    mx = wave_max(mx); const float inv = mx > 0.f ? 127.f / mx : 0.f; if (lane == 0) P_RSH[m] = mx * (1.f / 127.f);
                    unsigned* o4 = (unsigned*)((unsigned char*)P_H + (size_t)m * DM) + lane;
#pragma unroll
                    for (int j = 0; j < 16; ++j) o4[64 * j] = pack4_i8(v[j].x * inv, v[j].y * inv, v[j].z * inv, v[j].w * inv);
                } else {
                u32x2* o8 = (u32x2*)(P_H + (size_t)m * DM) + lane;
#pragma unroll
                for (int j = 0; j < 16; ++j) { const f32x4 gg = ((const f32x4*)gv)[64 * j + lane]; u32x2 w; w.x = cvt_pk_bf16(v[j].x * rstd * gg.x, v[j].y * rstd * gg.y); w.y = cvt_pk_bf16(v[j].z * rstd * gg.z, v[j].w * rstd * gg.w); o8[64 * j] = w; }
                }
            }
        }
        SEAM();

        if (RUN() && EN(2)) { LOCAL_TID();
            pg8::Gemm gm{P_H, I8_IN ? DM / 2 : DM, P_WINT, TG, NIN, I8_IN ? DM / 2 : DM}; pg8::StaticOrder S; S.init(TG, NIN, G, bx);
            pg8::EpiStoreT<I8_IN != 0, WS_RSH, WS_CSIN> E{P_P, NIN, C_GATE / 256, C_KPE / 256, ATT_CINIT ? CS_DIFF : 1.f, ws};
            REP_LOOP_GEMM { int l2_ = lane_id_fresh(); asm volatile("" : "+v"(l2_)); pg8::gemm_phase<pg8::EpiStoreT<I8_IN != 0, WS_RSH, WS_CSIN>, I8_IN ? 2 : 0>(ldsL, gm, S, E, wave * 64 + l2_); }
        }
        SEAM();

        if (RUN() && EN(3)) { LOCAL_TID();
            const float* gq = A->in[I_QNG]; const float* gkv = A->in[I_KVNG];
            for (int m = gw; m < TG; m += NGW) {
                bf16* prow = P_P + (size_t)m * NIN;
                { u32x4 a = *(const u32x4*)(prow + C_QLAT + lane * 8), b = *(const u32x4*)(prow + C_QLAT + 512 + lane * 8);
                  float x[16] = {bf_lo(a.x), bf_hi(a.x), bf_lo(a.y), bf_hi(a.y), bf_lo(a.z), bf_hi(a.z), bf_lo(a.w), bf_hi(a.w), bf_lo(b.x), bf_hi(b.x), bf_lo(b.y), bf_hi(b.y), bf_lo(b.z), bf_hi(b.z), bf_lo(b.w), bf_hi(b.w)};
                  float s = 0.f;
#pragma unroll
                  for (int j = 0; j < 16; ++j) s += x[j] * x[j];
                  const float rstd = 1.0f / sqrtf(wave_sum(s) * (1.f / 1024) + EPS);
                  const f32x4 g0 = *(const f32x4*)(gq + lane * 8), g1 = *(const f32x4*)(gq + lane * 8 + 4), g2 = *(const f32x4*)(gq + 512 + lane * 8), g3 = *(const f32x4*)(gq + 512 + lane * 8 + 4);
                  u32x4 oa, ob;
                  oa.x = cvt_pk_bf16(x[0] * rstd * g0.x, x[1] * rstd * g0.y); oa.y = cvt_pk_bf16(x[2] * rstd * g0.z, x[3] * rstd * g0.w); oa.z = cvt_pk_bf16(x[4] * rstd * g1.x, x[5] * rstd * g1.y); oa.w = cvt_pk_bf16(x[6] * rstd * g1.z, x[7] * rstd * g1.w);
                  ob.x = cvt_pk_bf16(x[8] * rstd * g2.x, x[9] * rstd * g2.y); ob.y = cvt_pk_bf16(x[10] * rstd * g2.z, x[11] * rstd * g2.w); ob.z = cvt_pk_bf16(x[12] * rstd * g3.x, x[13] * rstd * g3.y); ob.w = cvt_pk_bf16(x[14] * rstd * g3.z, x[15] * rstd * g3.w);
                  if (I8_MID) { float y[16]; float mx = 0.f; const float gg[16] = {g0.x, g0.y, g0.z, g0.w, g1.x, g1.y, g1.z, g1.w, g2.x, g2.y, g2.z, g2.w, g3.x, g3.y, g3.z, g3.w};
#pragma unroll
                      for (int j = 0; j < 16; ++j) { y[j] = x[j] * rstd * gg[j]; mx = __builtin_fmaxf(mx, __builtin_fabsf(y[j])); }
                      mx = wave_max(mx); const float inv = mx > 0.f ? 127.f / mx : 0.f; if (lane == 0) ((float*)(ws + WS_RSQL))[m] = mx * (1.f / 127.f);
                      u32x2 q0, q1; q0.x = pack4_i8(y[0] * inv, y[1] * inv, y[2] * inv, y[3] * inv); q0.y = pack4_i8(y[4] * inv, y[5] * inv, y[6] * inv, y[7] * inv);
                      q1.x = pack4_i8(y[8] * inv, y[9] * inv, y[10] * inv, y[11] * inv); q1.y = pack4_i8(y[12] * inv, y[13] * inv, y[14] * inv, y[15] * inv);
                      *(u32x2*)(P_QL8 + (size_t)m * 1024 + lane * 8) = q0; *(u32x2*)(P_QL8 + (size_t)m * 1024 + 512 + lane * 8) = q1;
                  } else { *(u32x4*)(prow + C_QLAT + lane * 8) = oa; *(u32x4*)(prow + C_QLAT + 512 + lane * 8) = ob; } }
                { u32x4 a = *(const u32x4*)(prow + C_KVLAT + lane * 8);
                  float x[8] = {bf_lo(a.x), bf_hi(a.x), bf_lo(a.y), bf_hi(a.y), bf_lo(a.z), bf_hi(a.z), bf_lo(a.w), bf_hi(a.w)};
                  float s = 0.f;
#pragma unroll
                  for (int j = 0; j < 8; ++j) s += x[j] * x[j];
                  const float rstd = 1.0f / sqrtf(wave_sum(s) * (1.f / 512) + EPS);
                  const f32x4 g0 = *(const f32x4*)(gkv + lane * 8), g1 = *(const f32x4*)(gkv + lane * 8 + 4);
                  u32x4 oa;
                  oa.x = cvt_pk_bf16(x[0] * rstd * g0.x, x[1] * rstd * g0.y); oa.y = cvt_pk_bf16(x[2] * rstd * g0.z, x[3] * rstd * g0.w); oa.z = cvt_pk_bf16(x[4] * rstd * g1.x, x[5] * rstd * g1.y); oa.w = cvt_pk_bf16(x[6] * rstd * g1.z, x[7] * rstd * g1.w);
                  if (I8_MID) { float y[8]; float mx = 0.f; const float gg[8] = {g0.x, g0.y, g0.z, g0.w, g1.x, g1.y, g1.z, g1.w};
#pragma unroll
                      for (int j = 0; j < 8; ++j) { y[j] = x[j] * rstd * gg[j]; mx = __builtin_fmaxf(mx, __builtin_fabsf(y[j])); }
                      mx = wave_max(mx); const float inv = mx > 0.f ? 127.f / mx : 0.f; if (lane == 0) ((float*)(ws + WS_RSKVL))[m] = mx * (1.f / 127.f);
                      u32x2 q0; q0.x = pack4_i8(y[0] * inv, y[1] * inv, y[2] * inv, y[3] * inv); q0.y = pack4_i8(y[4] * inv, y[5] * inv, y[6] * inv, y[7] * inv);
                      *(u32x2*)(P_KVL8 + (size_t)m * 512 + lane * 8) = q0;
                  } else *(u32x4*)(prow + C_KVLAT + lane * 8) = oa; }
                if (lane < 32) { const int pos = m & posmask; unsigned w = *(const unsigned*)(prow + C_KPE + 2 * lane); const float x1 = bf_lo(w), x2 = bf_hi(w);
                  const float c = P_COS[pos * 32 + lane], s = P_SIN[pos * 32 + lane];
                  *(unsigned*)(prow + C_KPE + 2 * lane) = cvt_pk_bf16(x1 * c - x2 * s, x1 * s + x2 * c); }
            }
        }
        SEAM();

        if (RUN() && EN(4)) { LOCAL_TID();
            if (EN(18)) { pg8::Gemm gm{I8_MID ? (const bf16*)P_QL8 : P_P + C_QLAT, I8_MID ? 512 : NIN, P_WQT, TG, NQ, I8_MID ? 512 : 1024}; pg8::StaticOrder S; S.init(TG, NQ, G, bx);
              pg8::EpiQT<I8_MID != 0> E{P_Q, NQ, ws, posmask}; REP_LOOP_GEMM { int l2_ = lane_id_fresh(); asm volatile("" : "+v"(l2_)); pg8::gemm_phase<pg8::EpiQT<I8_MID != 0>, I8_MID ? 2 : 0>(ldsL, gm, S, E, wave * 64 + l2_); } }
            if (EN(19)) { pg8::Gemm gm{I8_MID ? (const bf16*)P_KVL8 : P_P + C_KVLAT, I8_MID ? 256 : NIN, P_WKVT, TG, NKV, I8_MID ? 256 : 512}; pg8::StaticOrder S; S.init(TG, NKV, G, bx);
              pg8::EpiStoreT<I8_MID != 0, WS_RSKVL, WS_CSKV> E{P_KV, NKV, 0, 0, 1.f, ws}; REP_LOOP_GEMM { int l2_ = lane_id_fresh(); asm volatile("" : "+v"(l2_)); pg8::gemm_phase<pg8::EpiStoreT<I8_MID != 0, WS_RSKVL, WS_CSKV>, I8_MID ? 2 : 0>(ldsL, gm, S, E, wave * 64 + l2_); } }
        }
        SEAM();

        if (RUN() && EN(5)) { LOCAL_TID();
            const int wid = wave;
            const float lam = P_LAM[0];
            if (EN(16)) _Pragma("unroll 1") for (int rep = 0; rep < REP_DIFF; ++rep) for (int u = vcu; u < 512; u += G) {
                const int head = u >> 5, rb = u & 31, row0 = rb * 256, kbase = (seqlen == 4096) ? (rb >> 4) * 4096 : 0, qpos0 = row0 - kbase;
                __syncthreads();
                if (tid < 257) ((float*)(lds + att::OFF_TBL))[tid] = P_BIAS2[head * 260 + tid];
                __syncthreads();
#pragma unroll 1
                for (int c = 0; c < 2; ++c) {
                    att::Ptrs P;
                    P.q[0] = P_P + (size_t)row0 * NIN + C_DQ + head * 128 + c * 64; P.q[1] = P.q[0]; P.q[2] = P.q[0];
                    P.k[0] = P_P + (size_t)kbase * NIN + C_DK + head * 128 + c * 64; P.k[1] = P.k[0]; P.k[2] = P.k[0];
                    P.v = P_P + (size_t)kbase * NIN + C_DV + head * 128;
                    f32x16 o[4];
                    att::attn_body<1, true, 2, att::StrDiff>(P, seqlen, qpos0, 0.125f * 1.4426950408889634f, (LAS char*)ldsL, o, tid);
                    int tid_e = tid; asm volatile("" : "+v"(tid_e));
                    const int r32 = tid_e & 31, hh = (tid_e >> 5) & 1;
                    f32x4* myst = (f32x4*)(P_STASH + ((size_t)bx * 512 + tid_e) * 64);
                    if (c == 0) {
#pragma unroll
                        for (int d = 0; d < 4; ++d)
#pragma unroll
                            for (int r4 = 0; r4 < 4; ++r4) myst[d * 4 + r4] = (f32x4){o[d][4 * r4], o[d][4 * r4 + 1], o[d][4 * r4 + 2], o[d][4 * r4 + 3]};
                    } else {
                        float ss[16];
#pragma unroll
                        for (int r = 0; r < 16; ++r) ss[r] = 0.f;
#pragma unroll
                        for (int d = 0; d < 4; ++d)
#pragma unroll
                            for (int r4 = 0; r4 < 4; ++r4) { const f32x4 s0 = myst[d * 4 + r4];
#pragma unroll
                                for (int j = 0; j < 4; ++j) { const float a = s0[j] - lam * o[d][4 * r4 + j]; o[d][4 * r4 + j] = a; ss[4 * r4 + j] += a * a; } }
#pragma unroll
                        for (int r = 0; r < 16; ++r) ss[r] = 0.8f / sqrtf(half_sum(ss[r]) * (1.f / 128) + EPS);
                        const float* sg = A->in[I_SUBG];
                        float gsub[4];
#pragma unroll
                        for (int d = 0; d < 4; ++d) gsub[d] = sg[d * 32 + r32];
#pragma unroll
                        for (int r = 0; r < 16; ++r) { bf16* orow = P_AO + (size_t)(row0 + wid * 32 + att::crow(r, hh)) * 2048 + head * 128 + r32;
#pragma unroll
                            for (int d = 0; d < 4; ++d) orow[d * 32] = (bf16)(cvt_pk_bf16(o[d][r] * ss[r] * gsub[d], 0.f) & 0xffffu); }
                    }
                }
            }
            if (EN(17)) _Pragma("unroll 1") for (int rep = 0; rep < REP_MLA; ++rep) for (int u = vcu; u < 512; u += G) {
                const int head = u >> 5, rb = u & 31, row0 = rb * 256, kbase = (seqlen == 4096) ? (rb >> 4) * 4096 : 0;
                att::Ptrs P;
                P.q[0] = P_Q + (size_t)row0 * NQ + head * 128; P.q[1] = P.q[0] + 64; P.q[2] = P_Q + (size_t)row0 * NQ + 2048 + head * 64;
                P.k[0] = P_KV + (size_t)kbase * NKV + head * 256; P.k[1] = P.k[0] + 64; P.k[2] = P_P + (size_t)kbase * NIN + C_KPE;
                P.v = P_KV + (size_t)kbase * NKV + head * 256 + 128;
                f32x16 o[4];
                att::attn_body<3, false, 1, att::StrMla>(P, seqlen, 0, 0.07216878364870323f * 1.4426950408889634f, (LAS char*)ldsL, o, tid);
                int tid_e = tid; asm volatile("" : "+v"(tid_e));
                const int r32 = tid_e & 31, hh = (tid_e >> 5) & 1;
#pragma unroll
                for (int r = 0; r < 16; ++r) { bf16* orow = P_BO + (size_t)(row0 + wid * 32 + att::crow(r, hh)) * 2048 + head * 128 + r32;
#pragma unroll
                    for (int d = 0; d < 4; ++d) orow[d * 32] = (bf16)(cvt_pk_bf16(o[d][r], 0.f) & 0xffffu); }
            }
        }
        SEAM();

#if I8_MID
        if (RUN()) { LOCAL_TID();
            for (int m = gw; m < 2 * TG; m += NGW) { const int row = m >> 1; const bool isB = m & 1;
                const bf16* srow = (isB ? P_BO : P_AO) + (size_t)row * 2048 + lane * 8; u32x4 a[4]; float mx = 0.f;
#pragma unroll
                for (int j = 0; j < 4; ++j) { a[j] = *(const u32x4*)(srow + 512 * j);
                    mx = __builtin_fmaxf(mx, __builtin_fmaxf(__builtin_fmaxf(__builtin_fmaxf(__builtin_fabsf(bf_lo(a[j].x)), __builtin_fabsf(bf_hi(a[j].x))), __builtin_fmaxf(__builtin_fabsf(bf_lo(a[j].y)), __builtin_fabsf(bf_hi(a[j].y)))),
                                                      __builtin_fmaxf(__builtin_fmaxf(__builtin_fabsf(bf_lo(a[j].z)), __builtin_fabsf(bf_hi(a[j].z))), __builtin_fmaxf(__builtin_fabsf(bf_lo(a[j].w)), __builtin_fabsf(bf_hi(a[j].w)))))); }
                mx = wave_max(mx); const float inv = mx > 0.f ? 127.f / mx : 0.f; if (lane == 0) ((float*)(ws + (isB ? WS_RSB : WS_RSA)))[row] = mx * (1.f / 127.f);
                unsigned char* drow = (isB ? P_BO8 : P_AO8) + (size_t)row * 2048 + lane * 8;
#pragma unroll
                for (int j = 0; j < 4; ++j) { u32x2 q; q.x = pack4_i8(bf_lo(a[j].x) * inv, bf_hi(a[j].x) * inv, bf_lo(a[j].y) * inv, bf_hi(a[j].y) * inv); q.y = pack4_i8(bf_lo(a[j].z) * inv, bf_hi(a[j].z) * inv, bf_lo(a[j].w) * inv, bf_hi(a[j].w) * inv); *(u32x2*)(drow + 512 * j) = q; }
            }
        }
        SEAM();
#endif

        if (RUN() && EN(6)) { LOCAL_TID();
            if (EN(20)) { pg8::Gemm gm{I8_MID ? (const bf16*)P_AO8 : P_AO, I8_MID ? 1024 : 2048, P_WAT, TG, DM, I8_MID ? 1024 : 2048}; pg8::StaticOrder S; S.init(TG, DM, G, bx);
              pg8::EpiGateAT<I8_MID != 0> E{P_MG, DM, P_P + C_GATE, NIN, ws}; REP_LOOP_GEMM { int l2_ = lane_id_fresh(); asm volatile("" : "+v"(l2_)); pg8::gemm_phase<pg8::EpiGateAT<I8_MID != 0>, I8_MID ? 2 : 0>(ldsL, gm, S, E, wave * 64 + l2_); } }
            if (EN(21)) { pg8::Gemm gm{I8_MID ? (const bf16*)P_BO8 : P_BO, I8_MID ? 1024 : 2048, P_WBT, TG, DM, I8_MID ? 1024 : 2048}; pg8::StaticOrder S; S.init(TG, DM, G, bx);
              pg8::EpiGateBT<I8_MID != 0> E{P_MG, DM, P_P + C_GATE + DM, NIN, P_MG, DM, ws}; REP_LOOP_GEMM { int l2_ = lane_id_fresh(); asm volatile("" : "+v"(l2_)); pg8::gemm_phase<pg8::EpiGateBT<I8_MID != 0>, I8_MID ? 2 : 0>(ldsL, gm, S, E, wave * 64 + l2_); } }
        }
        SEAM();

#if I8_MID
        if (RUN()) { LOCAL_TID();
            for (int m = gw; m < TG; m += NGW) {
                const bf16* srow = P_MG + (size_t)m * DM + lane * 8; u32x4 a[8]; float mx = 0.f;
#pragma unroll
                for (int j = 0; j < 8; ++j) { a[j] = *(const u32x4*)(srow + 512 * j);
                    mx = __builtin_fmaxf(mx, __builtin_fmaxf(__builtin_fmaxf(__builtin_fmaxf(__builtin_fabsf(bf_lo(a[j].x)), __builtin_fabsf(bf_hi(a[j].x))), __builtin_fmaxf(__builtin_fabsf(bf_lo(a[j].y)), __builtin_fabsf(bf_hi(a[j].y)))),
                                                      __builtin_fmaxf(__builtin_fmaxf(__builtin_fabsf(bf_lo(a[j].z)), __builtin_fabsf(bf_hi(a[j].z))), __builtin_fmaxf(__builtin_fabsf(bf_lo(a[j].w)), __builtin_fabsf(bf_hi(a[j].w)))))); }
                mx = wave_max(mx); const float inv = mx > 0.f ? 127.f / mx : 0.f; if (lane == 0) ((float*)(ws + WS_RSM))[m] = mx * (1.f / 127.f);
                unsigned char* drow = P_MG8 + (size_t)m * DM + lane * 8;
#pragma unroll
                for (int j = 0; j < 8; ++j) { u32x2 q; q.x = pack4_i8(bf_lo(a[j].x) * inv, bf_hi(a[j].x) * inv, bf_lo(a[j].y) * inv, bf_hi(a[j].y) * inv); q.y = pack4_i8(bf_lo(a[j].z) * inv, bf_hi(a[j].z) * inv, bf_lo(a[j].w) * inv, bf_hi(a[j].w) * inv); *(u32x2*)(drow + 512 * j) = q; }
            }
        }
        SEAM();
#endif

        if (RUN() && EN(7)) { LOCAL_TID();
            pg8::Gemm gm{I8_MID ? (const bf16*)P_MG8 : P_MG, I8_MID ? DM / 2 : DM, P_WOT, TG, DM, I8_MID ? DM / 2 : DM}; pg8::StaticOrder S; S.init(TG, DM, G, bx);
            pg8::EpiResT<I8_MID != 0, false> E{XG(), P_X1 + (size_t)g * TG * DM, DM, 1.f, ws}; REP_LOOP_GEMM { int l2_ = lane_id_fresh(); asm volatile("" : "+v"(l2_)); pg8::gemm_phase<pg8::EpiResT<I8_MID != 0, false>, I8_MID ? 2 : 0>(ldsL, gm, S, E, wave * 64 + l2_); }
        }
        SEAM();

    }

    if (RUN() && EN(8)) { LOCAL_TID();
        const float* gv = A->in[I_RFG];
        for (int m = gw; m < NTOK; m += NGW) {
            const u32x2* xr = (const u32x2*)(P_X1 + (size_t)m * DM) + lane; f32x4 v[16]; float s = 0.f;
#pragma unroll
            for (int j = 0; j < 16; ++j) { const u32x2 w = xr[64 * j]; v[j] = (f32x4){bf_lo(w.x), bf_hi(w.x), bf_lo(w.y), bf_hi(w.y)}; s += (v[j].x * v[j].x + v[j].y * v[j].y) + (v[j].z * v[j].z + v[j].w * v[j].w); }
            const float rstd = 1.0f / sqrtf(wave_sum(s) * (1.f / DM) + EPS);
            if (I8_UP) { float mx = 0.f;
#pragma unroll
                for (int j = 0; j < 16; ++j) { const f32x4 gg = ((const f32x4*)gv)[64 * j + lane]; v[j] = v[j] * rstd * gg; mx = __builtin_fmaxf(__builtin_fmaxf(mx, __builtin_fmaxf(__builtin_fabsf(v[j].x), __builtin_fabsf(v[j].y))), __builtin_fmaxf(__builtin_fabsf(v[j].z), __builtin_fabsf(v[j].w))); }
                mx = wave_max(mx); const float inv = mx > 0.f ? 127.f / mx : 0.f; if (lane == 0) P_RSHF[m] = mx * (1.f / 127.f);
                unsigned* o4 = (unsigned*)(P_HF + (size_t)m * DM) + lane;
#pragma unroll
                for (int j = 0; j < 16; ++j) o4[64 * j] = pack4_i8(v[j].x * inv, v[j].y * inv, v[j].z * inv, v[j].w * inv);
            } else {
            u32x2* o8 = (u32x2*)(P_H + (size_t)m * DM) + lane;
#pragma unroll
            for (int j = 0; j < 16; ++j) { const f32x4 gg = ((const f32x4*)gv)[64 * j + lane]; u32x2 w; w.x = cvt_pk_bf16(v[j].x * rstd * gg.x, v[j].y * rstd * gg.y); w.y = cvt_pk_bf16(v[j].z * rstd * gg.z, v[j].w * rstd * gg.w); o8[64 * j] = w; }
            }
        }
    }
    SEAM();

    if (RUN() && EN(9)) { LOCAL_TID();
        pg8::Gemm gm{(const bf16*)P_HF, DM / 2, P_WUPT, NTOK, NUP, DM / 2}; pg8::StaticOrder S; S.init(NTOK, NUP, G, bx);
#if CONV_FUSE
        static_assert(I8_UP && CONV_FUSE, "the all-token FFN stage needs the fused conv epilogue (int8 up GEMM)");
        pg8::EpiConv E{(unsigned char*)P_ACT, P_Y, A->in[I_CW], A->in[I_CB], ws, FP8_DOWN ? S_ACT8 : 1.f}; REP_LOOP_GEMM { int l2_ = lane_id_fresh(); asm volatile("" : "+v"(l2_)); pg8::gemm_phase<pg8::EpiConv, 2>(ldsL, gm, S, E, wave * 64 + l2_); }
#else
        pg8::EpiStoreT<I8_UP != 0, WS_RSH, WS_CSUP> E{P_Y, NUP, 0, 0, 1.f, ws}; REP_LOOP_GEMM { int l2_ = lane_id_fresh(); asm volatile("" : "+v"(l2_)); pg8::gemm_phase<pg8::EpiStoreT<I8_UP != 0, WS_RSH, WS_CSUP>, I8_UP ? 2 : 0>(ldsL, gm, S, E, wave * 64 + l2_); }
#endif
    }
    SEAM();

#if CONV_FUSE
    if (RUN() && EN(10)) { LOCAL_TID();
        const float* cw = A->in[I_CW]; const float* cb = A->in[I_CB];
        constexpr int NCB = DFF / 256, NITEM = NCB * (NTOK / 64) * 2;
        for (int it = gw; it < NITEM; it += NGW) {
            const int cbk = it % NCB, be = it / NCB, b = be >> 1, edge = be & 1, c0 = cbk * 256 + lane * 4, t = b * 64 + (edge ? 63 : 0);
            const int posmask = (t < NTOK / 2) ? 4095 : 8191;
            const int colg = (c0 >> 7) * 256 + (c0 & 127);
            const f32x4 wg0 = *(const f32x4*)(cw + c0), wg1 = *(const f32x4*)(cw + NUP + c0), wg2 = *(const f32x4*)(cw + 2 * NUP + c0), bg = *(const f32x4*)(cb + c0);
            const f32x4 wu0 = *(const f32x4*)(cw + DFF + c0), wu1 = *(const f32x4*)(cw + NUP + DFF + c0), wu2 = *(const f32x4*)(cw + 2 * NUP + DFF + c0), bu = *(const f32x4*)(cb + DFF + c0);
            auto ldyb = [&](int blk, int slot, f32x4& yg, f32x4& yu) {
                const bf16* p = P_Y + ((size_t)blk * 4 + slot) * NUP + colg; const u32x2 a = *(const u32x2*)p, bb = *(const u32x2*)(p + 128);
                yg = (f32x4){bf_lo(a.x), bf_hi(a.x), bf_lo(a.y), bf_hi(a.y)}; yu = (f32x4){bf_lo(bb.x), bf_hi(bb.x), bf_lo(bb.y), bf_hi(bb.y)}; };
            const f32x4 z = (f32x4){0.f, 0.f, 0.f, 0.f};
            f32x4 pg = z, pu = z, cg, cu, ng = z, nu = z;
            if (edge == 0) { ldyb(b, 0, cg, cu); ldyb(b, 1, ng, nu); if ((t & posmask) != 0) ldyb(b - 1, 3, pg, pu); }
            else { ldyb(b, 3, cg, cu); ldyb(b, 2, pg, pu); if (((t + 1) & posmask) != 0) ldyb(b + 1, 0, ng, nu); }
            const f32x4 ug = wg0 * pg + wg1 * cg + wg2 * ng + bg, uu = wu0 * pu + wu1 * cu + wu2 * nu + bu;
            float a[4];
#pragma unroll
            for (int j = 0; j < 4; ++j) a[j] = ug[j] * fast_sigmoid(ug[j]) * uu[j];
            if (FP8_DOWN) *(unsigned*)((unsigned char*)P_ACT + (size_t)t * DFF + c0) = pack4_fp8(a[0] * S_ACT8, a[1] * S_ACT8, a[2] * S_ACT8, a[3] * S_ACT8);
            else { u32x2 w; w.x = cvt_pk_bf16(a[0], a[1]); w.y = cvt_pk_bf16(a[2], a[3]); *(u32x2*)(P_ACT + (size_t)t * DFF + c0) = w; }
        }
    }
#else
    if (RUN() && EN(10)) { LOCAL_TID();
        const float* cw = A->in[I_CW]; const float* cb = A->in[I_CB];
        constexpr int RCH = 64, NCB = DFF / 256, NITEM = NCB * (TG / RCH);
        for (int it = gw; it < NITEM; it += NGW) {
            const int cbk = it % NCB, rc = it / NCB, c0 = cbk * 256 + lane * 4, t0 = rc * RCH;
            f32x4 wg0 = *(const f32x4*)(cw + c0), wg1 = *(const f32x4*)(cw + NUP + c0), wg2 = *(const f32x4*)(cw + 2 * NUP + c0), bg = *(const f32x4*)(cb + c0);
            f32x4 wu0 = *(const f32x4*)(cw + DFF + c0), wu1 = *(const f32x4*)(cw + NUP + DFF + c0), wu2 = *(const f32x4*)(cw + 2 * NUP + DFF + c0), bu = *(const f32x4*)(cb + DFF + c0);
            auto ldrow = [&](int t, f32x4& yg, f32x4& yu) {
                const u32x2 a = *(const u32x2*)(P_Y + (size_t)t * NUP + c0), b = *(const u32x2*)(P_Y + (size_t)t * NUP + DFF + c0);
                yg = (f32x4){bf_lo(a.x), bf_hi(a.x), bf_lo(a.y), bf_hi(a.y)}; yu = (f32x4){bf_lo(b.x), bf_hi(b.x), bf_lo(b.y), bf_hi(b.y)}; };
            const f32x4 z = (f32x4){0.f, 0.f, 0.f, 0.f};
            f32x4 pg = z, pu = z, cg, cu, ng, nu;
            if ((t0 & posmask) != 0) ldrow(t0 - 1, pg, pu);
            ldrow(t0, cg, cu);
#pragma unroll 4
            for (int t = t0; t < t0 + RCH; ++t) {
                if (((t + 1) & posmask) != 0) ldrow(t + 1, ng, nu); else { ng = z; nu = z; }
                const f32x4 ug = wg0 * pg + wg1 * cg + wg2 * ng + bg, uu = wu0 * pu + wu1 * cu + wu2 * nu + bu;
                float a[4];
#pragma unroll
                for (int j = 0; j < 4; ++j) a[j] = ug[j] * fast_sigmoid(ug[j]) * uu[j];
                if (FP8_DOWN) *(unsigned*)((unsigned char*)P_ACT + (size_t)t * DFF + c0) = pack4_fp8(a[0] * S_ACT8, a[1] * S_ACT8, a[2] * S_ACT8, a[3] * S_ACT8);
                else { u32x2 w; w.x = cvt_pk_bf16(a[0], a[1]); w.y = cvt_pk_bf16(a[2], a[3]); *(u32x2*)(P_ACT + (size_t)t * DFF + c0) = w; }
                pg = cg; pu = cu; cg = ng; cu = nu;
            }
        }
    }
#endif
    SEAM();

    if (RUN() && EN(11)) { LOCAL_TID();
        pg8::Gemm gm{P_ACT, FP8_DOWN ? DFF / 2 : DFF, P_WDT, NTOK, DM, FP8_DOWN ? DFF / 2 : DFF}; pg8::StaticOrder S; S.init(NTOK, DM, G, bx);
        pg8::EpiResT<false, true> E{P_X1, P_X1, DM, FP8_DOWN ? 1.f / (S_WD * S_ACT8) : 1.f, ws}; { int l2_ = lane_id_fresh(); asm volatile("" : "+v"(l2_)); pg8::gemm_phase<pg8::EpiResT<false, true>, FP8_DOWN ? 1 : 0>(ldsL, gm, S, E, wave * 64 + l2_); }
    }
    SEAM();

    if (RUN() && EN(12)) { LOCAL_TID();
        const float* gv = A->in[I_FNG];
        for (int m = gw; m < NTOK; m += NGW) {
            const u32x2* xr = (const u32x2*)(P_X1 + (size_t)m * DM) + lane; f32x4* orow = (f32x4*)(A->out + (size_t)m * DM) + lane; f32x4 v[16]; float s = 0.f;
#pragma unroll
            for (int j = 0; j < 16; ++j) { const u32x2 w = xr[64 * j]; v[j] = (f32x4){bf_lo(w.x), bf_hi(w.x), bf_lo(w.y), bf_hi(w.y)}; s += (v[j].x * v[j].x + v[j].y * v[j].y) + (v[j].z * v[j].z + v[j].w * v[j].w); }
            const float rstd = 1.0f / sqrtf(wave_sum(s) * (1.f / DM) + EPS);
#pragma unroll
            for (int j = 0; j < 16; ++j) { const f32x4 gg = ((const f32x4*)gv)[64 * j + lane]; orow[64 * j] = v[j] * rstd * gg; }
        }
    }
    SEAM();
#undef RUN
#undef SEAM
}

extern "C" void kernel_launch(void* const* d_in, const int* in_sizes, int n_in, void* d_out, int out_size, void* d_ws, size_t ws_size, hipStream_t stream) {
    static int grid = 0;
    if (grid == 0) {
        if (n_in != 23 || out_size != NTOK * DM || ws_size < WS_END) { fprintf(stderr, "kernel_launch: unexpected shapes: n_in %d out %d ws %zu (need %zu)\n", n_in, out_size, ws_size, (size_t)WS_END); grid = -1; return; }
        int dev = 0, cus = 0, per_cu = 0;
        if (hipGetDevice(&dev) != hipSuccess || hipDeviceGetAttribute(&cus, hipDeviceAttributeMultiprocessorCount, dev) != hipSuccess) { grid = -1; return; }
        if (hipFuncSetAttribute((const void*)enc_fwd, hipFuncAttributeMaxDynamicSharedMemorySize, LDS_BYTES) != hipSuccess) { fprintf(stderr, "kernel_launch: hipFuncSetAttribute failed\n"); grid = -1; return; }
        if (hipOccupancyMaxActiveBlocksPerMultiprocessor(&per_cu, (const void*)enc_fwd, NWAVES * 64, LDS_BYTES) != hipSuccess || per_cu < 1) { fprintf(stderr, "kernel_launch: occupancy query says %d\n", per_cu); per_cu = 1; }
        (void)hipGetLastError();
        grid = cus;
    }
    if (grid < 0) return;
    (void)hipMemsetAsync((char*)d_ws + WS_CTL, 0, CTL_ZERO_BYTES, stream);
    Args a{};
    for (int i = 0; i < 23; ++i) a.in[i] = (const float*)d_in[i];
    a.out = (float*)d_out; a.ws = (unsigned char*)d_ws;
    for (int i = 0; i < 32; ++i) a.invf[i] = powf(10000.0f, -(float)(2 * i) / 64.0f);
#if MK_PER_STEP_LAUNCH
    for (int s = 0; s < NSTEPS; ++s) { a.lo = s; a.hi = s + 1; hipLaunchKernelGGL(enc_fwd, dim3(grid), dim3(NWAVES * 64), LDS_BYTES, stream, a); }
#else
    a.lo = 0; a.hi = NSTEPS;
    hipLaunchKernelGGL(enc_fwd, dim3(grid), dim3(NWAVES * 64), LDS_BYTES, stream, a);
#endif
    const hipError_t le = hipPeekAtLastError();
    if (le != hipSuccess) fprintf(stderr, "kernel_launch: launch failed: %s\n", hipGetErrorName(le));
}
```

Measured before the change: 13.18 ms.

## Hoist attention RMSNorm and output projection out of per-group loop to all tokens

The pre-attention RMSNorm+int8 quantize now runs once over all 32768 tokens before the group loop, writing into an all-token int8 buffer with per-row scales. The W_out residual GEMM also moves out of the loop and runs once over all tokens, reading the mixer output from an all-token int8 buffer and choosing the prompt or sample residual source per row tile. This removes per-group grid barriers and small GEMM phases and gives larger, better-filled GEMMs. In exchange, workspace grows for the all-token buffers, and the step program now hard-requires the int8 paths.

```diff
diff --git a/kernel.hip b/kernel.hip
--- a/kernel.hip
+++ b/kernel.hip
@@ -80,15 +80,15 @@
 constexpr size_t WS_WIN = 4 * MiB, WS_WQ = WS_WIN + (size_t)NIN * DM * EB_IN, WS_WKV = WS_WQ + (size_t)NQ * 1024 * EB_MID, WS_WA = WS_WKV + (size_t)NKV * 512 * EB_MID, WS_WB = WS_WA + (size_t)DM * 2048 * EB_MID,
                  WS_WO = WS_WB + (size_t)DM * 2048 * EB_MID, WS_WUP = WS_WO + (size_t)DM * DM * EB_MID, WS_WD = WS_WUP + (size_t)NUP * DM * EB_UP, WS_WEND = WS_WD + (size_t)DM * DFF * EB_DN;
 constexpr size_t WS_ACT = (WS_WEND + MiB - 1) / MiB * MiB;
-constexpr size_t WS_H = WS_ACT, WS_P = WS_ACT + 64 * MiB, WS_Q = WS_ACT + 316 * MiB, WS_KV = WS_ACT + 364 * MiB, WS_AO = WS_ACT + 428 * MiB, WS_BO = WS_ACT + 460 * MiB, WS_MG = WS_ACT + 492 * MiB, WS_STASH = WS_ACT + 556 * MiB;
-constexpr size_t WS_QL8 = WS_ACT + 588 * MiB, WS_KVL8 = WS_ACT + 596 * MiB, WS_AO8 = WS_ACT + 600 * MiB, WS_BO8 = WS_ACT + 616 * MiB, WS_MG8 = WS_ACT + 632 * MiB;
-constexpr size_t WS_MIX_END = WS_ACT + 664 * MiB;
-static_assert(WS_P + (size_t)TG * NIN * 2 <= WS_Q, "mixer map");
-constexpr size_t WS_HF = WS_ACT, WS_Y = WS_HF + (size_t)NTOK * DM * EB_UP, WS_ACTV = WS_Y + (size_t)(NTOK / 64) * 4 * NUP * 2, WS_FFN_END = WS_ACTV + (size_t)NTOK * DFF * EB_DN;
+constexpr size_t WS_P = WS_ACT, WS_Q = WS_P + 252 * MiB, WS_KV = WS_Q + 48 * MiB, WS_AO = WS_KV + 64 * MiB, WS_BO = WS_AO + 32 * MiB, WS_MG = WS_BO + 32 * MiB, WS_STASH = WS_MG + 64 * MiB;
+constexpr size_t WS_QL8 = WS_STASH + 32 * MiB, WS_KVL8 = WS_QL8 + 8 * MiB, WS_AO8 = WS_KVL8 + 4 * MiB, WS_BO8 = WS_AO8 + 16 * MiB, WS_MIX_END = WS_BO8 + 16 * MiB;
+static_assert(WS_P + (size_t)TG * NIN * 2 <= WS_Q && (size_t)TG * NQ * 2 <= 48 * MiB && (size_t)TG * NKV * 2 <= 64 * MiB && (size_t)TG * DM * 2 <= 64 * MiB, "mixer map");
+constexpr size_t WS_Y = WS_ACT, WS_ACTV = WS_Y + (size_t)(NTOK / 64) * 4 * NUP * 2, WS_FFN_END = WS_ACTV + (size_t)NTOK * DFF * EB_DN;
 constexpr size_t WS_X1 = ((WS_MIX_END > WS_FFN_END ? WS_MIX_END : WS_FFN_END) + MiB - 1) / MiB * MiB;
-constexpr size_t WS_END = WS_X1 + (size_t)NTOK * DM * 2;
-constexpr size_t WS_RSHF = 3 * MiB + 576 * 1024;
-static_assert(WS_RSM + 32768 <= WS_RSHF && WS_RSHF + (size_t)NTOK * 4 <= 4 * MiB, "scale arrays");
+constexpr size_t WS_HF = WS_X1 + (size_t)NTOK * DM * 2, WS_MG8 = WS_HF + (size_t)NTOK * DM, WS_END = WS_MG8 + (size_t)NTOK * DM;
+static_assert(EB_IN == 1 && EB_UP == 1 && EB_MID == 1, "the all-token row buffers are int8");
+constexpr size_t WS_RSHF = 3 * MiB + 576 * 1024, WS_RSMA = 3 * MiB + 704 * 1024;
+static_assert(WS_RSM + 32768 <= WS_RSHF && WS_RSMA + (size_t)NTOK * 4 <= 4 * MiB, "scale arrays");
 
 namespace pg8 {
 constexpr int BM = 256, BK = 64, HALF = 128, HTB = HALF * BK * 2, STAGE_BYTES = 8 * HTB, NXCD = 8, WGM = 8;
@@ -220,11 +220,11 @@
 }
 
 template <bool SC, size_t RSOFF = 0, size_t CSOFF = 0> struct EpiStoreT {
-    bf16* O; int ldc; int sig_lo, sig_hi; float scale; const unsigned char* wsb;
+    bf16* O; int ldc; int sig_lo, sig_hi; float scale; const unsigned char* wsb; int rsrow;
     template <class AccT> __device__ __forceinline__ void operator()(const AccT (&acc)[2][2][4][2], const Unit& u, int wr, int wc, int fr, int fq) const {
         const bool sig = (u.pn >= sig_lo && u.pn < sig_hi);
         const int row0 = u.pm * BM + wr * 64 + fr, col0 = u.pn * BM + wc * 32 + 8 * fq;
-        const float* rs = (const float*)(wsb + RSOFF); const float* cs = (const float*)(wsb + CSOFF);
+        const float* rs = (const float*)(wsb + RSOFF) + rsrow; const float* cs = (const float*)(wsb + CSOFF);
         const float tsc = (u.pn < 8) ? scale : 1.f;
         f32x4 cv[2][2];
 #pragma unroll
@@ -320,10 +320,11 @@
     }
 };
 template <bool SC, bool SRCB> struct EpiResT {
-    const void* src; bf16* dst; int ld; float scale; const unsigned char* wsb;
+    const void* src; const void* src2; int split_pm; bf16* dst; int ld; float scale; const unsigned char* wsb;
     template <class AccT> __device__ __forceinline__ void operator()(const AccT (&acc)[2][2][4][2], const Unit& u, int wr, int wc, int fr, int fq) const {
         const int row0 = u.pm * BM + wr * 64 + fr, col0 = u.pn * BM + wc * 32 + 8 * fq;
-        const float* rs = (const float*)(wsb + WS_RSM); const float* cs = (const float*)(wsb + WS_CSO);
+        const float* rs = (const float*)(wsb + WS_RSMA); const float* cs = (const float*)(wsb + WS_CSO);
+        const char* sbase = (u.pm < split_pm) ? (const char*)src : (const char*)src2 - (size_t)split_pm * BM * ld * (SRCB ? 2 : 4);
         f32x4 cv[2][2];
 #pragma unroll
         for (int bj = 0; bj < 2; ++bj) { if constexpr (SC) { cv[bj][0] = *(const f32x4*)(cs + col0 + bj * HALF); cv[bj][1] = *(const f32x4*)(cs + col0 + bj * HALF + 4); } else { cv[bj][0] = (f32x4){scale, scale, scale, scale}; cv[bj][1] = cv[bj][0]; } }
@@ -336,8 +337,8 @@
                 for (int mm = 0; mm < 2; ++mm) { const int m = 2 * mh + mm; const size_t off = (size_t)(row0 + ai * HALF + m * 16) * ld + col0; rsv[mm] = 1.f; if constexpr (SC) rsv[mm] = rs[row0 + ai * HALF + m * 16];
 #pragma unroll
                     for (int bj = 0; bj < 2; ++bj) {
-                        if constexpr (SRCB) { const u32x4 w = *(const u32x4*)((const bf16*)src + off + bj * HALF); sv[mm][bj][0] = (f32x4){bf_lo(w.x), bf_hi(w.x), bf_lo(w.y), bf_hi(w.y)}; sv[mm][bj][1] = (f32x4){bf_lo(w.z), bf_hi(w.z), bf_lo(w.w), bf_hi(w.w)}; }
-                        else { const float* sp = (const float*)src + off + bj * HALF; sv[mm][bj][0] = *(const f32x4*)sp; sv[mm][bj][1] = *(const f32x4*)(sp + 4); } } }
+                        if constexpr (SRCB) { const u32x4 w = *(const u32x4*)((const bf16*)sbase + off + bj * HALF); sv[mm][bj][0] = (f32x4){bf_lo(w.x), bf_hi(w.x), bf_lo(w.y), bf_hi(w.y)}; sv[mm][bj][1] = (f32x4){bf_lo(w.z), bf_hi(w.z), bf_lo(w.w), bf_hi(w.w)}; }
+                        else { const float* sp = (const float*)sbase + off + bj * HALF; sv[mm][bj][0] = *(const f32x4*)sp; sv[mm][bj][1] = *(const f32x4*)(sp + 4); } } }
 #pragma unroll
                 for (int mm = 0; mm < 2; ++mm) { const int m = 2 * mh + mm; const size_t off = (size_t)(row0 + ai * HALF + m * 16) * ld + col0;
 #pragma unroll
@@ -775,7 +776,6 @@
 #define P_BO8 ((unsigned char*)(ws + WS_BO8))
 #define P_MG8 ((unsigned char*)(ws + WS_MG8))
 #define P_X1 ((bf16*)(ws + WS_X1))
-#define P_H ((bf16*)(ws + WS_H))
 #define P_HF ((unsigned char*)(ws + WS_HF))
 #define P_RSHF ((float*)(ws + WS_RSHF))
 #define P_P ((bf16*)(ws + WS_P))
@@ -789,7 +789,8 @@
 #define P_ACT ((bf16*)(ws + WS_ACTV))
 #define XG() ((g < 2) ? A->in[I_XP] + (size_t)g * TG * DM : A->in[I_XS] + (size_t)(g - 2) * TG * DM)
 #define OG() (A->out + (size_t)g * TG * DM)
-constexpr int NSTEP_PER_GROUP = I8_MID ? 9 : 7, NSTEPS = NGRP * NSTEP_PER_GROUP + 5;
+constexpr int NSTEP_PER_GROUP = 7, NSTEPS = 1 + NGRP * NSTEP_PER_GROUP + 6;
+static_assert(I8_MID, "step program written for the int8 mixer path");
 
 __global__ void __launch_bounds__(NWAVES * 64, 2) enc_fwd(Args args) {
     extern __shared__ __attribute__((aligned(16))) unsigned char lds[];
@@ -853,36 +854,36 @@
         }
     }
 
+    if (RUN() && EN(1)) { LOCAL_TID();
+        const float* gv = A->in[I_RAG];
+        for (int m = gw; m < NTOK; m += NGW) {
+            const f32x4* xr = (const f32x4*)((m < NTOK / 2 ? A->in[I_XP] + (size_t)m * DM : A->in[I_XS] + (size_t)(m - NTOK / 2) * DM)) + lane; f32x4 v[16]; float s = 0.f;
+#pragma unroll
+            for (int j = 0; j < 16; ++j) { v[j] = xr[64 * j]; s += (v[j].x * v[j].x + v[j].y * v[j].y) + (v[j].z * v[j].z + v[j].w * v[j].w); }
+            const float rstd = 1.0f / sqrtf(wave_sum(s) * (1.f / DM) + EPS);
+            if (I8_IN) { float mx = 0.f;
+#pragma unroll
+                for (int j = 0; j < 16; ++j) { const f32x4 gg = ((const f32x4*)gv)[64 * j + lane]; v[j] = v[j] * rstd * gg; mx = __builtin_fmaxf(__builtin_fmaxf(mx, __builtin_fmaxf(__builtin_fabsf(v[j].x), __builtin_fabsf(v[j].y))), __builtin_fmaxf(__builtin_fabsf(v[j].z), __builtin_fabsf(v[j].w))); }
+                mx = wave_max(mx); const float inv = mx > 0.f ? 127.f / mx : 0.f; if (lane == 0) P_RSHF[m] = mx * (1.f / 127.f);
+                unsigned* o4 = (unsigned*)(P_HF + (size_t)m * DM) + lane;
+#pragma unroll
+                for (int j = 0; j < 16; ++j) o4[64 * j] = pack4_i8(v[j].x * inv, v[j].y * inv, v[j].z * inv, v[j].w * inv);
+            } else {
+            u32x2* o8 = (u32x2*)((bf16*)P_HF + (size_t)m * DM) + lane;
+#pragma unroll
+            for (int j = 0; j < 16; ++j) { const f32x4 gg = ((const f32x4*)gv)[64 * j + lane]; u32x2 w; w.x = cvt_pk_bf16(v[j].x * rstd * gg.x, v[j].y * rstd * gg.y); w.y = cvt_pk_bf16(v[j].z * rstd * gg.z, v[j].w * rstd * gg.w); o8[64 * j] = w; }
+            }
+        }
+    }
+    SEAM();
+
     for (int g = 0; g < NGRP; ++g) {
         const int seqlen = (g < 2) ? 4096 : 8192, posmask = seqlen - 1;
 
-        if (RUN() && EN(1)) { LOCAL_TID();
-            const float* gv = A->in[I_RAG];
-            for (int m = gw; m < TG; m += NGW) {
-                const f32x4* xr = (const f32x4*)(XG() + (size_t)m * DM) + lane; f32x4 v[16]; float s = 0.f;
-#pragma unroll
-                for (int j = 0; j < 16; ++j) { v[j] = xr[64 * j]; s += (v[j].x * v[j].x + v[j].y * v[j].y) + (v[j].z * v[j].z + v[j].w * v[j].w); }
-                const float rstd = 1.0f / sqrtf(wave_sum(s) * (1.f / DM) + EPS);
-                if (I8_IN) { float mx = 0.f;
-#pragma unroll
-                    for (int j = 0; j < 16; ++j) { const f32x4 gg = ((const f32x4*)gv)[64 * j + lane]; v[j] = v[j] * rstd * gg; mx = __builtin_fmaxf(__builtin_fmaxf(mx, __builtin_fmaxf(__builtin_fabsf(v[j].x), __builtin_fabsf(v[j].y))), __builtin_fmaxf(__builtin_fabsf(v[j].z), __builtin_fabsf(v[j].w))); }
-                    mx = wave_max(mx); const float inv = mx > 0.f ? 127.f / mx : 0.f; if (lane == 0) P_RSH[m] = mx * (1.f / 127.f);
-                    unsigned* o4 = (unsigned*)((unsigned char*)P_H + (size_t)m * DM) + lane;
-#pragma unroll
-                    for (int j = 0; j < 16; ++j) o4[64 * j] = pack4_i8(v[j].x * inv, v[j].y * inv, v[j].z * inv, v[j].w * inv);
-                } else {
-                u32x2* o8 = (u32x2*)(P_H + (size_t)m * DM) + lane;
-#pragma unroll
-                for (int j = 0; j < 16; ++j) { const f32x4 gg = ((const f32x4*)gv)[64 * j + lane]; u32x2 w; w.x = cvt_pk_bf16(v[j].x * rstd * gg.x, v[j].y * rstd * gg.y); w.y = cvt_pk_bf16(v[j].z * rstd * gg.z, v[j].w * rstd * gg.w); o8[64 * j] = w; }
-                }
-            }
-        }
-        SEAM();
-
         if (RUN() && EN(2)) { LOCAL_TID();
-            pg8::Gemm gm{P_H, I8_IN ? DM / 2 : DM, P_WINT, TG, NIN, I8_IN ? DM / 2 : DM}; pg8::StaticOrder S; S.init(TG, NIN, G, bx);
-            pg8::EpiStoreT<I8_IN != 0, WS_RSH, WS_CSIN> E{P_P, NIN, C_GATE / 256, C_KPE / 256, ATT_CINIT ? CS_DIFF : 1.f, ws};
-            REP_LOOP_GEMM { int l2_ = lane_id_fresh(); asm volatile("" : "+v"(l2_)); pg8::gemm_phase<pg8::EpiStoreT<I8_IN != 0, WS_RSH, WS_CSIN>, I8_IN ? 2 : 0>(ldsL, gm, S, E, wave * 64 + l2_); }
+            pg8::Gemm gm{(const bf16*)(P_HF + (size_t)g * TG * DM), DM / 2, P_WINT, TG, NIN, DM / 2}; pg8::StaticOrder S; S.init(TG, NIN, G, bx);
+            pg8::EpiStoreT<I8_IN != 0, WS_RSHF, WS_CSIN> E{P_P, NIN, C_GATE / 256, C_KPE / 256, ATT_CINIT ? CS_DIFF : 1.f, ws, g * TG};
+            REP_LOOP_GEMM { int l2_ = lane_id_fresh(); asm volatile("" : "+v"(l2_)); pg8::gemm_phase<pg8::EpiStoreT<I8_IN != 0, WS_RSHF, WS_CSIN>, I8_IN ? 2 : 0>(ldsL, gm, S, E, wave * 64 + l2_); }
         }
         SEAM();
 
@@ -935,7 +936,7 @@
             if (EN(18)) { pg8::Gemm gm{I8_MID ? (const bf16*)P_QL8 : P_P + C_QLAT, I8_MID ? 512 : NIN, P_WQT, TG, NQ, I8_MID ? 512 : 1024}; pg8::StaticOrder S; S.init(TG, NQ, G, bx);
               pg8::EpiQT<I8_MID != 0> E{P_Q, NQ, ws, posmask}; REP_LOOP_GEMM { int l2_ = lane_id_fresh(); asm volatile("" : "+v"(l2_)); pg8::gemm_phase<pg8::EpiQT<I8_MID != 0>, I8_MID ? 2 : 0>(ldsL, gm, S, E, wave * 64 + l2_); } }
             if (EN(19)) { pg8::Gemm gm{I8_MID ? (const bf16*)P_KVL8 : P_P + C_KVLAT, I8_MID ? 256 : NIN, P_WKVT, TG, NKV, I8_MID ? 256 : 512}; pg8::StaticOrder S; S.init(TG, NKV, G, bx);
-              pg8::EpiStoreT<I8_MID != 0, WS_RSKVL, WS_CSKV> E{P_KV, NKV, 0, 0, 1.f, ws}; REP_LOOP_GEMM { int l2_ = lane_id_fresh(); asm volatile("" : "+v"(l2_)); pg8::gemm_phase<pg8::EpiStoreT<I8_MID != 0, WS_RSKVL, WS_CSKV>, I8_MID ? 2 : 0>(ldsL, gm, S, E, wave * 64 + l2_); } }
+              pg8::EpiStoreT<I8_MID != 0, WS_RSKVL, WS_CSKV> E{P_KV, NKV, 0, 0, 1.f, ws, 0}; REP_LOOP_GEMM { int l2_ = lane_id_fresh(); asm volatile("" : "+v"(l2_)); pg8::gemm_phase<pg8::EpiStoreT<I8_MID != 0, WS_RSKVL, WS_CSKV>, I8_MID ? 2 : 0>(ldsL, gm, S, E, wave * 64 + l2_); } }
         }
         SEAM();
 
@@ -1037,8 +1038,8 @@
                 for (int j = 0; j < 8; ++j) { a[j] = *(const u32x4*)(srow + 512 * j);
                     mx = __builtin_fmaxf(mx, __builtin_fmaxf(__builtin_fmaxf(__builtin_fmaxf(__builtin_fabsf(bf_lo(a[j].x)), __builtin_fabsf(bf_hi(a[j].x))), __builtin_fmaxf(__builtin_fabsf(bf_lo(a[j].y)), __builtin_fabsf(bf_hi(a[j].y)))),
                                                       __builtin_fmaxf(__builtin_fmaxf(__builtin_fabsf(bf_lo(a[j].z)), __builtin_fabsf(bf_hi(a[j].z))), __builtin_fmaxf(__builtin_fabsf(bf_lo(a[j].w)), __builtin_fabsf(bf_hi(a[j].w)))))); }
-                mx = wave_max(mx); const float inv = mx > 0.f ? 127.f / mx : 0.f; if (lane == 0) ((float*)(ws + WS_RSM))[m] = mx * (1.f / 127.f);
-                unsigned char* drow = P_MG8 + (size_t)m * DM + lane * 8;
+                mx = wave_max(mx); const float inv = mx > 0.f ? 127.f / mx : 0.f; if (lane == 0) ((float*)(ws + WS_RSMA))[g * TG + m] = mx * (1.f / 127.f);
+                unsigned char* drow = P_MG8 + (size_t)(g * TG + m) * DM + lane * 8;
 #pragma unroll
                 for (int j = 0; j < 8; ++j) { u32x2 q; q.x = pack4_i8(bf_lo(a[j].x) * inv, bf_hi(a[j].x) * inv, bf_lo(a[j].y) * inv, bf_hi(a[j].y) * inv); q.y = pack4_i8(bf_lo(a[j].z) * inv, bf_hi(a[j].z) * inv, bf_lo(a[j].w) * inv, bf_hi(a[j].w) * inv); *(u32x2*)(drow + 512 * j) = q; }
             }
@@ -1046,13 +1047,13 @@
         SEAM();
 #endif
 
-        if (RUN() && EN(7)) { LOCAL_TID();
-            pg8::Gemm gm{I8_MID ? (const bf16*)P_MG8 : P_MG, I8_MID ? DM / 2 : DM, P_WOT, TG, DM, I8_MID ? DM / 2 : DM}; pg8::StaticOrder S; S.init(TG, DM, G, bx);
-            pg8::EpiResT<I8_MID != 0, false> E{XG(), P_X1 + (size_t)g * TG * DM, DM, 1.f, ws}; REP_LOOP_GEMM { int l2_ = lane_id_fresh(); asm volatile("" : "+v"(l2_)); pg8::gemm_phase<pg8::EpiResT<I8_MID != 0, false>, I8_MID ? 2 : 0>(ldsL, gm, S, E, wave * 64 + l2_); }
-        }
-        SEAM();
-
-    }
+    }
+
+    if (RUN() && EN(7)) { LOCAL_TID();
+        pg8::Gemm gm{(const bf16*)P_MG8, DM / 2, P_WOT, NTOK, DM, DM / 2}; pg8::StaticOrder S; S.init(NTOK, DM, G, bx);
+        pg8::EpiResT<I8_MID != 0, false> E{A->in[I_XP], A->in[I_XS], NTOK / 2 / 256, P_X1, DM, 1.f, ws}; REP_LOOP_GEMM { int l2_ = lane_id_fresh(); asm volatile("" : "+v"(l2_)); pg8::gemm_phase<pg8::EpiResT<I8_MID != 0, false>, I8_MID ? 2 : 0>(ldsL, gm, S, E, wave * 64 + l2_); }
+    }
+    SEAM();
 
     if (RUN() && EN(8)) { LOCAL_TID();
         const float* gv = A->in[I_RFG];
@@ -1069,7 +1070,7 @@
 #pragma unroll
                 for (int j = 0; j < 16; ++j) o4[64 * j] = pack4_i8(v[j].x * inv, v[j].y * inv, v[j].z * inv, v[j].w * inv);
             } else {
-            u32x2* o8 = (u32x2*)(P_H + (size_t)m * DM) + lane;
+            u32x2* o8 = (u32x2*)((bf16*)P_HF + (size_t)m * DM) + lane;
 #pragma unroll
             for (int j = 0; j < 16; ++j) { const f32x4 gg = ((const f32x4*)gv)[64 * j + lane]; u32x2 w; w.x = cvt_pk_bf16(v[j].x * rstd * gg.x, v[j].y * rstd * gg.y); w.y = cvt_pk_bf16(v[j].z * rstd * gg.z, v[j].w * rstd * gg.w); o8[64 * j] = w; }
             }
@@ -1083,7 +1084,7 @@
         static_assert(I8_UP && CONV_FUSE, "the all-token FFN stage needs the fused conv epilogue (int8 up GEMM)");
         pg8::EpiConv E{(unsigned char*)P_ACT, P_Y, A->in[I_CW], A->in[I_CB], ws, FP8_DOWN ? S_ACT8 : 1.f}; REP_LOOP_GEMM { int l2_ = lane_id_fresh(); asm volatile("" : "+v"(l2_)); pg8::gemm_phase<pg8::EpiConv, 2>(ldsL, gm, S, E, wave * 64 + l2_); }
 #else
-        pg8::EpiStoreT<I8_UP != 0, WS_RSH, WS_CSUP> E{P_Y, NUP, 0, 0, 1.f, ws}; REP_LOOP_GEMM { int l2_ = lane_id_fresh(); asm volatile("" : "+v"(l2_)); pg8::gemm_phase<pg8::EpiStoreT<I8_UP != 0, WS_RSH, WS_CSUP>, I8_UP ? 2 : 0>(ldsL, gm, S, E, wave * 64 + l2_); }
+        pg8::EpiStoreT<I8_UP != 0, WS_RSHF, WS_CSUP> E{P_Y, NUP, 0, 0, 1.f, ws, 0}; REP_LOOP_GEMM { int l2_ = lane_id_fresh(); asm volatile("" : "+v"(l2_)); pg8::gemm_phase<pg8::EpiStoreT<I8_UP != 0, WS_RSHF, WS_CSUP>, I8_UP ? 2 : 0>(ldsL, gm, S, E, wave * 64 + l2_); }
 #endif
     }
     SEAM();
@@ -1146,7 +1147,7 @@
 
     if (RUN() && EN(11)) { LOCAL_TID();
         pg8::Gemm gm{P_ACT, FP8_DOWN ? DFF / 2 : DFF, P_WDT, NTOK, DM, FP8_DOWN ? DFF / 2 : DFF}; pg8::StaticOrder S; S.init(NTOK, DM, G, bx);
-        pg8::EpiResT<false, true> E{P_X1, P_X1, DM, FP8_DOWN ? 1.f / (S_WD * S_ACT8) : 1.f, ws}; { int l2_ = lane_id_fresh(); asm volatile("" : "+v"(l2_)); pg8::gemm_phase<pg8::EpiResT<false, true>, FP8_DOWN ? 1 : 0>(ldsL, gm, S, E, wave * 64 + l2_); }
+        pg8::EpiResT<false, true> E{P_X1, P_X1, 1 << 30, P_X1, DM, FP8_DOWN ? 1.f / (S_WD * S_ACT8) : 1.f, ws}; { int l2_ = lane_id_fresh(); asm volatile("" : "+v"(l2_)); pg8::gemm_phase<pg8::EpiResT<false, true>, FP8_DOWN ? 1 : 0>(ldsL, gm, S, E, wave * 64 + l2_); }
     }
     SEAM();
 
```

Result: no change. 13.13 ms (-0.4%).
